# Optimization experiments

Measured on AMD Instinct MI355X. Metric: run time of the kernel, lower is better.

Reference implementation:

```python
"""Hybrid bidirectional encoder trunk with parallel head groups (Hymba-style).

Each layer: RMSNorm -> ONE combined input projection whose columns are split into
(a) a grouped-query attention group (16 q heads / 4 kv heads, head_dim 128, per-head
RMS-normalised q/k, 2-D axial rotary over a GRID_W-wide token grid, bidirectional,
swept in 128-query blocks) and (b) a short gated convolution group (B, C gates and a
centred depthwise width-3 convolution, 16 channel groups of 128). Each group output is
group-RMS-normalised, the two are concatenated and sent through ONE output projection,
then a residual add. Then RMSNorm -> squared-ReLU MLP (4*D_MODEL) -> residual add.
A final RMSNorm closes the trunk.

Inputs:  x_prompt (BATCH, SEQ, D_MODEL), x_sample (DEC_BATCH, DEC_SEQ, D_MODEL), weights.
Outputs: (y_prompt (BATCH, SEQ, D_MODEL), y_sample (DEC_BATCH, DEC_SEQ, D_MODEL)).
"""
import jax, jax.numpy as jnp
from jax import lax
import numpy as np

D_MODEL = 4096
BATCH = 4
SEQ = 4096
DEPTH = 1
DEC_BATCH = 2
DEC_SEQ = 4096

GRID_W = 64
HEAD_DIM = 128
N_Q_HEADS = 16
N_KV_HEADS = 4
ATTN_WIDTH = N_Q_HEADS * HEAD_DIM
KV_WIDTH = N_KV_HEADS * HEAD_DIM
CONV_WIDTH = D_MODEL - ATTN_WIDTH
CONV_GROUPS = 16
CONV_GROUP_DIM = CONV_WIDTH // CONV_GROUPS
CONV_K = 3
D_FF = 4 * D_MODEL
Q_BLOCK = 128
ROPE_THETA = 10000.0
ROPE_AXIS_DIM = HEAD_DIM // 2
EPS = 1e-6
IN_WIDTH = ATTN_WIDTH + 2 * KV_WIDTH + 3 * CONV_WIDTH


def rmsnorm(x, g):
    xf = x.astype(jnp.float32)
    xf = xf * lax.rsqrt(jnp.mean(xf * xf, axis=-1, keepdims=True) + EPS)
    return (xf * g.astype(jnp.float32)).astype(x.dtype)


def axial_rope_tables(seq_len):
    n_rows = seq_len // GRID_W
    row = jnp.repeat(jnp.arange(n_rows, dtype=jnp.float32), GRID_W)
    col = jnp.tile(jnp.arange(GRID_W, dtype=jnp.float32), n_rows)
    freqs = ROPE_THETA ** (-jnp.arange(0, ROPE_AXIS_DIM, 2, dtype=jnp.float32) / ROPE_AXIS_DIM)
    ang = jnp.stack([row[:, None] * freqs, col[:, None] * freqs], axis=1)
    return jnp.cos(ang), jnp.sin(ang)


def apply_axial_rope(x, cos, sin):
    b, s, h, d = x.shape
    xr = x.astype(jnp.float32).reshape(b, s, h, 2, 2, ROPE_AXIS_DIM // 2)
    x1 = xr[..., 0, :]
    x2 = xr[..., 1, :]
    c = cos[None, :, None]
    sn = sin[None, :, None]
    out = jnp.stack([x1 * c - x2 * sn, x2 * c + x1 * sn], axis=-2)
    return out.reshape(b, s, h, d).astype(x.dtype)


def blocked_gqa(q, k, v):
    b, s, hq, d = q.shape
    g = hq // N_KV_HEADS
    n_blk = s // Q_BLOCK
    scale = HEAD_DIM ** -0.5
    qb = q.reshape(b, n_blk, Q_BLOCK, N_KV_HEADS, g, d).transpose(1, 0, 2, 3, 4, 5)

    def one_block(qi):
        sc = jnp.einsum('bqkgd,bskd->bkgqs', qi, k, preferred_element_type=jnp.float32) * scale
        p = jax.nn.softmax(sc, axis=-1).astype(v.dtype)
        return jnp.einsum('bkgqs,bskd->bqkgd', p, v)

    out = lax.map(one_block, qb)
    return out.transpose(1, 0, 2, 3, 4, 5).reshape(b, s, hq * d)


def centred_depthwise_conv3(u, w):
    up = jnp.pad(u, ((0, 0), (1, 1), (0, 0)))
    return w[0] * up[:, :-2] + w[1] * up[:, 1:-1] + w[2] * up[:, 2:]


def hybrid_layer(x, cos, sin, w_in, q_norm, k_norm, conv_w, attn_grp_norm,
                 conv_grp_norm, w_out, mix_norm, mlp_norm, w_up, w_down):
    b, s, _ = x.shape
    h = rmsnorm(x, mix_norm)
    z = h @ w_in
    cuts = np.cumsum([ATTN_WIDTH, KV_WIDTH, KV_WIDTH, CONV_WIDTH, CONV_WIDTH]).tolist()
    q, k, v, bg, cg, u = jnp.split(z, cuts, axis=-1)

    q = rmsnorm(q.reshape(b, s, N_Q_HEADS, HEAD_DIM), q_norm)
    k = rmsnorm(k.reshape(b, s, N_KV_HEADS, HEAD_DIM), k_norm)
    v = v.reshape(b, s, N_KV_HEADS, HEAD_DIM)
    q = apply_axial_rope(q, cos, sin)
    k = apply_axial_rope(k, cos, sin)
    a = blocked_gqa(q, k, v)
    a = rmsnorm(a.reshape(b, s, N_Q_HEADS, HEAD_DIM),
                attn_grp_norm.reshape(N_Q_HEADS, HEAD_DIM)).reshape(b, s, ATTN_WIDTH)

    c = bg * centred_depthwise_conv3(cg * u, conv_w)
    c = rmsnorm(c.reshape(b, s, CONV_GROUPS, CONV_GROUP_DIM),
                conv_grp_norm.reshape(CONV_GROUPS, CONV_GROUP_DIM)).reshape(b, s, CONV_WIDTH)

    x = x + jnp.concatenate([a, c], axis=-1) @ w_out

    h2 = rmsnorm(x, mlp_norm)
    x = x + jnp.square(jax.nn.relu(h2 @ w_up)) @ w_down
    return x


def run_trunk(x, w_in, q_norm, k_norm, conv_w, attn_grp_norm, conv_grp_norm,
              w_out, mix_norm, mlp_norm, w_up, w_down, final_norm):
    cos, sin = axial_rope_tables(x.shape[1])
    for l in range(DEPTH):
        x = hybrid_layer(x, cos, sin, w_in[l], q_norm[l], k_norm[l], conv_w[l],
                         attn_grp_norm[l], conv_grp_norm[l], w_out[l], mix_norm[l],
                         mlp_norm[l], w_up[l], w_down[l])
    return rmsnorm(x, final_norm)


def setup_inputs(seed: int = 0) -> dict:
    key = jax.random.key(seed)
    ks = jax.random.split(key, 16)
    f32 = jnp.float32

    def gain(k, shape):
        return 1.0 + 0.02 * jax.random.normal(k, shape, f32)

    return {
        "x_prompt": jax.random.normal(ks[0], (BATCH, SEQ, D_MODEL), f32),
        "x_sample": jax.random.normal(ks[1], (DEC_BATCH, DEC_SEQ, D_MODEL), f32),
        "w_in": jax.random.normal(ks[2], (DEPTH, D_MODEL, IN_WIDTH), f32) * D_MODEL ** -0.5,
        "q_norm": gain(ks[3], (DEPTH, HEAD_DIM)),
        "k_norm": gain(ks[4], (DEPTH, HEAD_DIM)),
        "conv_w": jax.random.normal(ks[5], (DEPTH, CONV_K, CONV_WIDTH), f32) * CONV_K ** -0.5,
        "attn_grp_norm": gain(ks[6], (DEPTH, ATTN_WIDTH)),
        "conv_grp_norm": gain(ks[7], (DEPTH, CONV_WIDTH)),
        "w_out": jax.random.normal(ks[8], (DEPTH, D_MODEL, D_MODEL), f32) * D_MODEL ** -0.5,
        "mix_norm": gain(ks[9], (DEPTH, D_MODEL)),
        "mlp_norm": gain(ks[10], (DEPTH, D_MODEL)),
        "w_up": jax.random.normal(ks[11], (DEPTH, D_MODEL, D_FF), f32) * D_MODEL ** -0.5,
        "w_down": jax.random.normal(ks[12], (DEPTH, D_FF, D_MODEL), f32) * D_FF ** -0.5,
        "final_norm": gain(ks[13], (D_MODEL,)),
    }


def reference(x_prompt, x_sample, w_in, q_norm, k_norm, conv_w, attn_grp_norm,
              conv_grp_norm, w_out, mix_norm, mlp_norm, w_up, w_down, final_norm):
    y_prompt = run_trunk(x_prompt, w_in, q_norm, k_norm, conv_w, attn_grp_norm,
                         conv_grp_norm, w_out, mix_norm, mlp_norm, w_up, w_down, final_norm)
    y_sample = run_trunk(x_sample, w_in, q_norm, k_norm, conv_w, attn_grp_norm,
                         conv_grp_norm, w_out, mix_norm, mlp_norm, w_up, w_down, final_norm)
    return (y_prompt, y_sample)
```

## Files before the change

### kernel.hip

```cpp
#include <hip/hip_runtime.h>
#include <cstdio>
#include <cstdint>

#ifndef MK_PER_PHASE
#define MK_PER_PHASE 0
#endif

namespace pg8 {
#define PG8_LAS __attribute__((address_space(3)))
typedef unsigned short bf16_t;
typedef short bf16x8 __attribute__((ext_vector_type(8)));
typedef float f32x4 __attribute__((ext_vector_type(4)));
typedef unsigned u32x4 __attribute__((ext_vector_type(4)));
constexpr int BM = 256, BK = 64, HALF = 128, HTB = HALF * BK * 2, STAGE_BYTES = 8 * HTB, NXCD = 8, WGM = 8;

__host__ __device__ __forceinline__ int lds_byte(int r, int c) { const int st = (r >> 4) * 2 + (c >> 5), rr = r & 15, cc = c & 31, ob = rr * 64 + cc * 2; return st * 1024 + (ob ^ (((ob >> 9) & 1) << 5)); }
__host__ __device__ __forceinline__ void stage_rc(int b, int& R, int& C) { const int st = b / 1024, sb = b % 1024, swz = sb ^ (((sb >> 9) & 1) << 5); R = (st >> 1) * 16 + swz / 64; C = (st & 1) * 32 + (swz % 64) / 2; }
__host__ __device__ __forceinline__ int perm32(int rho) { const int n = rho >> 4, i = rho & 15; return 8 * (i >> 2) + 4 * n + (i & 3); }

struct Unit { int pm, pn; };
struct Gemm { const bf16_t* A; const bf16_t* Bt; int M, N, K; };

struct StaticOrder {
    int nM, nN, nwg, G, c;
    __host__ __device__ void init(int M, int N, int G_, int c_) { nM = M / BM; nN = N / BM; nwg = nM * nN; G = G_; c = c_; }
    __host__ __device__ bool next(int i, Unit& u) const {
        const long L = (long)i * G + c; if (L >= nwg) return false;
        int wgid = (int)L; { const int q = nwg / NXCD, r = nwg % NXCD, xcd = wgid % NXCD, off = wgid / NXCD; wgid = (xcd < r ? xcd * (q + 1) : r * (q + 1) + (xcd - r) * q) + off; }
        const int nig = WGM * nN, gid = wgid / nig, fm = gid * WGM, gsz = (nM - fm) < WGM ? (nM - fm) : WGM;
        u.pm = fm + ((wgid % nig) % gsz); u.pn = (wgid % nig) / gsz; return true;
    }
    __device__ __forceinline__ void a_ready(const Unit&) const {}
    __device__ __forceinline__ void done(const Unit&) const {}
};

__device__ __forceinline__ unsigned cvt_pk_bf16(float lo, float hi) { unsigned r; asm volatile("v_cvt_pk_bf16_f32 %0, %1, %2" : "=v"(r) : "v"(lo), "v"(hi)); return r; }

template <int ACT> struct EpiBf16 {
    static constexpr bool PERM = true, AFTER_DRAIN = false;
    bf16_t* O; int ldc;
    __device__ __forceinline__ void operator()(const f32x4 (&acc)[2][2][4][2], const Unit& u, int wr, int wc, int fr, int fq) const {
        const int row0 = u.pm * BM + wr * 64 + fr; const int col0 = u.pn * BM + wc * 32 + 8 * fq;
#pragma unroll
        for (int ai = 0; ai < 2; ++ai)
#pragma unroll
            for (int m = 0; m < 4; ++m) { bf16_t* rowp = O + (size_t)(row0 + ai * HALF + m * 16) * ldc + col0;
#pragma unroll
                for (int bj = 0; bj < 2; ++bj) { f32x4 v0 = acc[ai][bj][m][0], v1 = acc[ai][bj][m][1];
                    if (ACT == 1) {
#pragma unroll
                        for (int j = 0; j < 4; ++j) { const float a = fmaxf(v0[j], 0.f), b = fmaxf(v1[j], 0.f); v0[j] = a * a; v1[j] = b * b; } }
                    u32x4 w; w.x = cvt_pk_bf16(v0[0], v0[1]); w.y = cvt_pk_bf16(v0[2], v0[3]); w.z = cvt_pk_bf16(v1[0], v1[1]); w.w = cvt_pk_bf16(v1[2], v1[3]);
                    *(u32x4*)(rowp + bj * HALF) = w; } }
    }
};
struct EpiResF32 {
    static constexpr bool PERM = false, AFTER_DRAIN = false;
    const float* base0; const float* base1; int split_row; float* out; int ldc;
    __device__ __forceinline__ void operator()(const f32x4 (&acc)[2][2][4][2], const Unit& u, int wr, int wc, int fr, int fq) const {
        const int row0 = u.pm * BM + wr * 64 + fr, col0 = u.pn * BM + wc * 32 + 4 * fq;
        const float* bp = (u.pm * BM < split_row) ? base0 : base1;
#pragma unroll
        for (int ai = 0; ai < 2; ++ai)
#pragma unroll
            for (int m = 0; m < 4; ++m) { const size_t off = (size_t)(row0 + ai * HALF + m * 16) * ldc + col0;
#pragma unroll
                for (int bj = 0; bj < 2; ++bj)
#pragma unroll
                    for (int n = 0; n < 2; ++n) { const f32x4 bs = *(const f32x4*)(bp + off + bj * HALF + n * 16); *(f32x4*)(out + off + bj * HALF + n * 16) = bs + acc[ai][bj][m][n]; }
                asm volatile("" ::: "memory"); }
    }
};

template <class Epi, class Sched, bool ALIGN_EPI = false, bool SP2 = false>
__device__ __forceinline__ void gemm_phase(PG8_LAS unsigned char* lds, const Gemm g, const Sched& S, const Epi& E) {
    int tid = threadIdx.x; asm volatile("" : "+v"(tid));
    const int wid = __builtin_amdgcn_readfirstlane(tid >> 6), lane = tid & 63, wr = wid >> 2, wc = wid & 3, fr = lane & 15, fq = lane >> 4;
    const int K = g.K, nt = K / BK;
    unsigned voffA[2], voffB[2];
#pragma unroll
    for (int i = 0; i < 2; ++i) { int R, C; stage_rc(tid * 16 + i * 8192, R, C); const int Rb = Epi::PERM ? ((R & ~31) + perm32(R & 31)) : R;
        voffA[i] = (unsigned)(R * K + C) * 2u; voffB[i] = (unsigned)(Rb * K + C) * 2u; }
    const size_t kstep = (size_t)(BK * 2);
    const size_t hstep = (size_t)HALF * K * 2;
    const size_t tstep = 2 * hstep;
    const unsigned ldsw = (unsigned)wid * 1024u;
    const int aoff = lds_byte(wr * 64 + fr, fq * 8), boff = lds_byte(wc * 32 + fr, fq * 8);
#define PG8_SA(b, h) (((b) * 2 + (h)) * HTB)
#define PG8_SB(b, h) ((4 + (b) * 2 + (h)) * HTB)
#define PG8_STAGE(bufoff, gbase, voff) do { _Pragma("unroll") for (int _i = 0; _i < 2; ++_i) \
        __builtin_amdgcn_global_load_lds((const unsigned*)((const char*)(gbase) + (voff)[_i]), (PG8_LAS unsigned*)(lds + (bufoff) + ldsw + _i * 8192), 16, 0, 0); } while (0)
#define PG8_LDA(dst, b, h) do { _Pragma("unroll") for (int m = 0; m < 4; ++m) _Pragma("unroll") for (int k = 0; k < 2; ++k) dst[m][k] = *(const PG8_LAS bf16x8*)(lds + PG8_SA(b, h) + aoff + m * 2048 + k * 1024); } while (0)
#define PG8_LDB(dst, b, h) do { _Pragma("unroll") for (int n = 0; n < 2; ++n) _Pragma("unroll") for (int k = 0; k < 2; ++k) dst[n][k] = *(const PG8_LAS bf16x8*)(lds + PG8_SB(b, h) + boff + n * 2048 + k * 1024); } while (0)
#define PG8_MMA(ai, bj, At, Bt) do { __builtin_amdgcn_s_setprio(1); _Pragma("unroll") for (int m = 0; m < 4; ++m) _Pragma("unroll") for (int n = 0; n < 2; ++n) _Pragma("unroll") for (int k = 0; k < 2; ++k) \
        acc[ai][bj][m][n] = __builtin_amdgcn_mfma_f32_16x16x32_bf16(Bt[n][k], At[m][k], acc[ai][bj][m][n], 0, 0, 0); __builtin_amdgcn_s_setprio(0); } while (0)
#define PG8_WAIT_V(n) asm volatile("s_waitcnt vmcnt(" #n ")" ::: "memory")
#define PG8_WAIT_L(n) asm volatile("s_waitcnt lgkmcnt(" #n ")" ::: "memory")
#define PG8_BAR __builtin_amdgcn_s_barrier()
#define PG8_SCHED __builtin_amdgcn_sched_barrier(0)
    Unit cur, nxt; int ui = 0;
    if (!S.next(0, cur)) return;
    f32x4 acc[2][2][4][2];
#pragma unroll
    for (int a = 0; a < 2; ++a)
#pragma unroll
        for (int b = 0; b < 2; ++b)
#pragma unroll
            for (int m = 0; m < 4; ++m)
#pragma unroll
                for (int n = 0; n < 2; ++n) acc[a][b][m][n] = (f32x4){0.f, 0.f, 0.f, 0.f};
    bf16x8 At[4][2], B0[2][2], B1[2][2];
    const char* cA = (const char*)g.A + (size_t)cur.pm * tstep; const char* cB = (const char*)g.Bt + (size_t)cur.pn * tstep;
    S.a_ready(cur);
    if constexpr (SP2) {
        PG8_STAGE(PG8_SB(0, 0), cB, voffB); PG8_STAGE(PG8_SB(0, 1), cB + hstep, voffB); PG8_STAGE(PG8_SA(0, 0), cA, voffA); PG8_STAGE(PG8_SA(0, 1), cA + hstep, voffA);
        if (wr == 1) PG8_BAR;
        PG8_WAIT_V(2); PG8_BAR;
        PG8_STAGE(PG8_SB(1, 0), cB + kstep, voffB); PG8_STAGE(PG8_SA(1, 0), cA + kstep, voffA); PG8_STAGE(PG8_SB(1, 1), cB + hstep + kstep, voffB);
        PG8_WAIT_V(6); PG8_BAR;
    } else {
        PG8_STAGE(PG8_SB(0, 0), cB, voffB); PG8_STAGE(PG8_SA(0, 0), cA, voffA); PG8_STAGE(PG8_SB(0, 1), cB + hstep, voffB); PG8_STAGE(PG8_SA(0, 1), cA + hstep, voffA);
        if (wr == 1) PG8_BAR;
        PG8_WAIT_V(4); PG8_BAR;
        PG8_STAGE(PG8_SB(1, 0), cB + kstep, voffB); PG8_STAGE(PG8_SA(1, 0), cA + kstep, voffA); PG8_STAGE(PG8_SB(1, 1), cB + hstep + kstep, voffB);
        PG8_WAIT_V(6); PG8_BAR;
    }
    for (;;) {
        const bool has_next = S.next(ui + 1, nxt);
        const char* nA = has_next ? (const char*)g.A + (size_t)nxt.pm * tstep : cA; const char* nB = has_next ? (const char*)g.Bt + (size_t)nxt.pn * tstep : cB;
        for (int t = 0; t < nt; t += 2) {
            const bool last = (t == nt - 2);
            const char* a1 = cA + (size_t)(t + 1) * kstep;
            const char* a2 = last ? nA : cA + (size_t)(t + 2) * kstep; const char* b2 = last ? nB : cB + (size_t)(t + 2) * kstep;
            const char* a3 = a2 + kstep; const char* b3 = b2 + kstep;
            if (last && has_next) S.a_ready(nxt);
            if constexpr (SP2) {
            PG8_LDB(B0, 0, 0); PG8_LDB(B1, 0, 1); PG8_SCHED; PG8_LDA(At, 0, 0); PG8_STAGE(PG8_SA(1, 1), a1 + hstep, voffA);
            PG8_WAIT_V(8); PG8_WAIT_L(0); PG8_BAR; PG8_MMA(0, 0, At, B0); PG8_MMA(0, 1, At, B1); PG8_BAR; PG8_SCHED;
            PG8_LDA(At, 0, 1); PG8_STAGE(PG8_SB(0, 0), b2, voffB); PG8_STAGE(PG8_SB(0, 1), b2 + hstep, voffB); PG8_STAGE(PG8_SA(0, 0), a2, voffA);
            PG8_WAIT_V(8); PG8_WAIT_L(0); PG8_BAR; PG8_MMA(1, 0, At, B0); PG8_MMA(1, 1, At, B1); PG8_BAR; PG8_SCHED;
            PG8_LDB(B0, 1, 0); PG8_LDB(B1, 1, 1); PG8_SCHED; PG8_LDA(At, 1, 0); PG8_STAGE(PG8_SA(0, 1), a2 + hstep, voffA);
            PG8_WAIT_V(8); PG8_WAIT_L(0); PG8_BAR; PG8_MMA(0, 0, At, B0); PG8_MMA(0, 1, At, B1); PG8_BAR; PG8_SCHED;
            PG8_LDA(At, 1, 1); PG8_STAGE(PG8_SB(1, 0), b3, voffB); PG8_STAGE(PG8_SB(1, 1), b3 + hstep, voffB); PG8_STAGE(PG8_SA(1, 0), a3, voffA);
            PG8_WAIT_V(8); PG8_WAIT_L(0); PG8_BAR; PG8_MMA(1, 0, At, B0); PG8_MMA(1, 1, At, B1); PG8_BAR; PG8_SCHED;
            } else {
            PG8_LDB(B0, 0, 0); PG8_SCHED; PG8_LDA(At, 0, 0); PG8_STAGE(PG8_SA(1, 1), a1 + hstep, voffA);
            PG8_WAIT_L(8); PG8_BAR; PG8_WAIT_L(0); PG8_MMA(0, 0, At, B0); PG8_BAR; PG8_SCHED;
            PG8_LDB(B1, 0, 1); PG8_STAGE(PG8_SB(0, 0), b2, voffB);
            PG8_BAR; PG8_WAIT_L(0); PG8_MMA(0, 1, At, B1); PG8_BAR;
            PG8_LDA(At, 0, 1); PG8_STAGE(PG8_SA(0, 0), a2, voffA);
            PG8_BAR; PG8_WAIT_L(0); PG8_MMA(1, 0, At, B0); PG8_BAR; PG8_SCHED;
            PG8_STAGE(PG8_SB(0, 1), b2 + hstep, voffB);
            PG8_WAIT_V(6); PG8_BAR; PG8_MMA(1, 1, At, B1); PG8_BAR;
            PG8_LDB(B0, 1, 0); PG8_SCHED; PG8_LDA(At, 1, 0); PG8_STAGE(PG8_SA(0, 1), a2 + hstep, voffA);
            PG8_WAIT_L(8); PG8_BAR; PG8_WAIT_L(0); PG8_MMA(0, 0, At, B0); PG8_BAR; PG8_SCHED;
            PG8_LDB(B1, 1, 1); PG8_STAGE(PG8_SB(1, 0), b3, voffB);
            PG8_BAR; PG8_WAIT_L(0); PG8_MMA(0, 1, At, B1); PG8_BAR;
            PG8_LDA(At, 1, 1); PG8_STAGE(PG8_SA(1, 0), a3, voffA);
            PG8_BAR; PG8_WAIT_L(0); PG8_MMA(1, 0, At, B0); PG8_BAR; PG8_SCHED;
            PG8_STAGE(PG8_SB(1, 1), b3 + hstep, voffB);
            PG8_WAIT_V(6); PG8_BAR; PG8_MMA(1, 1, At, B1); PG8_BAR;
            }
        }
        if constexpr (ALIGN_EPI) { if (wr == 0) PG8_BAR; }
        if constexpr (!Epi::AFTER_DRAIN) { E(acc, cur, wr, wc, fr, fq); S.done(cur); }
        if (!has_next) break;
#pragma unroll
        for (int a = 0; a < 2; ++a)
#pragma unroll
            for (int b = 0; b < 2; ++b)
#pragma unroll
                for (int m = 0; m < 4; ++m)
#pragma unroll
                    for (int n = 0; n < 2; ++n) acc[a][b][m][n] = (f32x4){0.f, 0.f, 0.f, 0.f};
        cur = nxt; cA = nA; cB = nB; ++ui;
        if constexpr (ALIGN_EPI) { if (wr == 1) PG8_BAR; }
    }
    PG8_WAIT_V(0);
    if constexpr (!ALIGN_EPI) { if (wr == 0) PG8_BAR; }
    PG8_BAR;
#undef PG8_SA
#undef PG8_SB
#undef PG8_STAGE
#undef PG8_LDA
#undef PG8_LDB
#undef PG8_MMA
#undef PG8_WAIT_V
#undef PG8_WAIT_L
#undef PG8_BAR
#undef PG8_SCHED
}
}

#ifndef PG8_SP2
#define PG8_SP2 true
#endif
#ifndef PG8_ALIGN
#define PG8_ALIGN true
#endif

constexpr int DM = 4096, NROWS = 24576, NPROMPT = 16384, SEQ = 4096, NSEQ = 6;
constexpr int INW = 9216, ATTW = 2048, KVW = 512, CONVW = 2048, DFF = 16384, HD = 128, NQH = 16, NKVH = 4;
constexpr int ZC_Q = 0, ZC_K = 2048, ZC_V = 2560, ZC_B = 3072, ZC_C = 5120, ZC_U = 7168;
constexpr float EPS = 1e-6f;
constexpr int MLP_ROWS = 4096, NCHUNK = NROWS / MLP_ROWS;
constexpr int NPHASE = 6 + 2 * NCHUNK + 1;

constexpr size_t MiB = 1u << 20;
constexpr size_t WS_CTL = 0, CTL_ZERO_BYTES = 1 * MiB;
constexpr size_t WS_WIN = 1 * MiB;
constexpr size_t WS_WOUT = WS_WIN + (size_t)INW * DM * 2;
constexpr size_t WS_WUP = WS_WOUT + (size_t)DM * DM * 2;
constexpr size_t WS_WDN = WS_WUP + (size_t)DFF * DM * 2;
constexpr size_t WS_H = WS_WDN + (size_t)DM * DFF * 2;
constexpr size_t WS_Z = WS_H + (size_t)NROWS * DM * 2;
constexpr size_t WS_END = WS_Z + (size_t)NROWS * INW * 2;
constexpr int CW_BAR = 4096;

constexpr int RING_OFF = 0, RING_BYTES = 131072;
constexpr int LDSCTL_OFF = 139264, MISC_OFF = LDSCTL_OFF + 320;
constexpr int LDS_BYTES = 147456;
constexpr int NWAVES = 8;

#define GAS __attribute__((address_space(1)))
#define LAS __attribute__((address_space(3)))
typedef unsigned short bf16;
typedef unsigned v4u __attribute__((ext_vector_type(4)));
typedef unsigned v2u __attribute__((ext_vector_type(2)));
typedef float f32x4 __attribute__((ext_vector_type(4)));
typedef short bf16x8 __attribute__((ext_vector_type(8)));
#define LDS_WAIT() asm volatile("s_waitcnt lgkmcnt(0)" ::: "memory")
#define VM_WAIT() asm volatile("s_waitcnt vmcnt(0)" ::: "memory")
__device__ __forceinline__ unsigned f2bf(float f) { unsigned u = __builtin_bit_cast(unsigned, f); return (u + 0x7fffu + ((u >> 16) & 1u)) >> 16; }
__device__ __forceinline__ unsigned pk2(float lo, float hi) { return f2bf(lo) | (f2bf(hi) << 16); }
__device__ __forceinline__ float bflo(unsigned w) { return __builtin_bit_cast(float, w << 16); }
__device__ __forceinline__ float bfhi(unsigned w) { return __builtin_bit_cast(float, w & 0xffff0000u); }
__device__ __forceinline__ float bf2f(bf16 b) { return __builtin_bit_cast(float, ((unsigned)b) << 16); }

#define XB_TMO      128
#define XB_XCNT(j)  (256  + 64 * (j))
#define XB_XSUB(j)  (1280 + 64 * (j))
#define XB_XGEN(j)  (2304 + 64 * (j))
#define XB_TOP      3328
#define XB_TOPGEN   3392
#define XCD_BAR_WORDS 3456
#define XB_SPIN_CAP (1u << 18)

__device__ __forceinline__ unsigned xb_ld(unsigned* p)              { return __hip_atomic_load(p, __ATOMIC_RELAXED, __HIP_MEMORY_SCOPE_AGENT); }
__device__ __forceinline__ unsigned xb_add(unsigned* p, unsigned v) { return __hip_atomic_fetch_add(p, v, __ATOMIC_RELAXED, __HIP_MEMORY_SCOPE_AGENT); }
__device__ __forceinline__ unsigned xb_xcc_id() { return (unsigned)__builtin_amdgcn_s_getreg((3 << 11) | 20) & 0xFu; }
#define XB_SPIN(cond, bar) do { unsigned _sp = 0; while (cond) { __builtin_amdgcn_s_sleep(1); \
    if ((++_sp & 255u) == 0u) { if (xb_ld(&(bar)[XB_TMO])) break; if (_sp > XB_SPIN_CAP) { atomicAdd(&(bar)[XB_TMO], 1u); break; } } } } while (0)

struct XcdBarrier { unsigned* bar; unsigned x; volatile LAS unsigned* st; };

__device__ __forceinline__ XcdBarrier xcd_barrier_post(unsigned* bar, volatile LAS unsigned* st) {
    XcdBarrier b; b.bar = bar; b.x = xb_xcc_id(); b.st = st;
    if (threadIdx.x == 0) (void)xb_add(&bar[XB_XCNT(b.x)], 1u);
    return b;
}
__device__ __forceinline__ void xcd_barrier_complete(unsigned* bar, unsigned x, unsigned& nloc, unsigned& nx) {
    const unsigned G = gridDim.x * gridDim.y * gridDim.z;
    unsigned sum, cnt, mine, sp = 0u;
    for (;;) {
        sum = 0u; cnt = 0u; mine = 0u;
#pragma unroll
        for (unsigned j = 0; j < 16; ++j) { const unsigned c = xb_ld(&bar[XB_XCNT(j)]); sum += c; cnt += (c > 0u) ? 1u : 0u; }
        if (sum == G) { mine = xb_ld(&bar[XB_XCNT(x)]); break; }
        __builtin_amdgcn_s_sleep(1);
        if ((++sp & 255u) == 0u) { if (xb_ld(&bar[XB_TMO])) break; if (sp > XB_SPIN_CAP) { atomicAdd(&bar[XB_TMO], 1u); break; } }
    }
    nloc = mine > 0u ? mine : 1u; nx = cnt > 0u ? cnt : 1u;
}
__device__ __forceinline__ void xcd_barrier(const XcdBarrier& b) {
    asm volatile("s_waitcnt vmcnt(0)" ::: "memory");
    __syncthreads();
    if (threadIdx.x == 0) {
        unsigned* bar = b.bar;
        __builtin_amdgcn_s_waitcnt(0);
        unsigned nloc = b.st[0], nx = b.st[1];
        if (nloc == 0u) { xcd_barrier_complete(bar, b.x, nloc, nx); b.st[0] = nloc; b.st[1] = nx; }
        const unsigned old = xb_add(&bar[XB_XSUB(b.x)], 1u);
        const unsigned gen = old / nloc;
        if (old + 1u == (gen + 1u) * nloc) {
            __builtin_amdgcn_fence(__ATOMIC_RELEASE, "agent");
            asm volatile("s_waitcnt vmcnt(0)" ::: "memory");
            const unsigned og = xb_add(&bar[XB_TOP], 1u);
            const unsigned tg = og / nx;
            if (og + 1u == (tg + 1u) * nx) xb_add(&bar[XB_TOPGEN], 1u);
            else XB_SPIN(xb_ld(&bar[XB_TOPGEN]) == tg, bar);
            __builtin_amdgcn_fence(__ATOMIC_ACQUIRE, "agent");
            xb_add(&bar[XB_XGEN(b.x)], 1u);
            asm volatile("s_waitcnt vmcnt(0)" ::: "memory");
        } else {
            XB_SPIN(xb_ld(&bar[XB_XGEN(b.x)]) == gen, bar);
            __builtin_amdgcn_fence(__ATOMIC_ACQUIRE, "agent");
            asm volatile("s_waitcnt vmcnt(0)" ::: "memory");
        }
    }
    __syncthreads();
}

__device__ __forceinline__ float wave_sum(float v) {
#pragma unroll
    for (int o = 1; o < 64; o <<= 1) v += __shfl_xor(v, o);
    return v;
}
template <int K, int N> __device__ __forceinline__ void p0_transpose_item(const float* W, bf16* WT, int item, int lane) {
    constexpr int nblk = N / 64; const int kb = item / nblk, nb = item % nblk, k0 = 64 * kb, n0 = 64 * nb;
    const GAS float* src = (const GAS float*)W + (size_t)k0 * N + n0;
    float v[64];
#pragma unroll
    for (int t = 0; t < 64; ++t) v[t] = src[(unsigned)(t * N) + (unsigned)lane];
    GAS v4u* dst = (GAS v4u*)(WT + (size_t)(n0 + lane) * K + k0);
#pragma unroll
    for (int c = 0; c < 8; ++c) { v4u o; o.x = pk2(v[8 * c], v[8 * c + 1]); o.y = pk2(v[8 * c + 2], v[8 * c + 3]); o.z = pk2(v[8 * c + 4], v[8 * c + 5]); o.w = pk2(v[8 * c + 6], v[8 * c + 7]); dst[c] = o; }
}
__device__ __forceinline__ void rms_row_to_bf16(const float* xrow, const float* g, bf16* orow, int lane) {
    const GAS f32x4* xr = (const GAS f32x4*)xrow + lane;
    f32x4 v[16]; float s = 0.f;
#pragma unroll
    for (int j = 0; j < 16; ++j) { v[j] = xr[64 * j]; s += (v[j].x * v[j].x + v[j].y * v[j].y) + (v[j].z * v[j].z + v[j].w * v[j].w); }
    const float rs = 1.0f / sqrtf(wave_sum(s) * (1.f / DM) + EPS);
    const GAS f32x4* gr = (const GAS f32x4*)g + lane;
    GAS v2u* o8 = (GAS v2u*)orow + lane;
#pragma unroll
    for (int j = 0; j < 16; ++j) { const f32x4 gg = gr[64 * j]; v2u w; w.x = pk2(v[j].x * rs * gg.x, v[j].y * rs * gg.y); w.y = pk2(v[j].z * rs * gg.z, v[j].w * rs * gg.w); o8[64 * j] = w; }
}
__device__ __forceinline__ void rms_row_inplace(float* xrow, const float* g, int lane) {
    GAS f32x4* xr = (GAS f32x4*)xrow + lane;
    f32x4 v[16]; float s = 0.f;
#pragma unroll
    for (int j = 0; j < 16; ++j) { v[j] = xr[64 * j]; s += (v[j].x * v[j].x + v[j].y * v[j].y) + (v[j].z * v[j].z + v[j].w * v[j].w); }
    const float rs = 1.0f / sqrtf(wave_sum(s) * (1.f / DM) + EPS);
    const GAS f32x4* gr = (const GAS f32x4*)g + lane;
#pragma unroll
    for (int j = 0; j < 16; ++j) { const f32x4 gg = gr[64 * j]; xr[64 * j] = (v[j] * rs) * gg; }
}

__device__ __forceinline__ void rope_table_build(LAS float* cosT, LAS float* sinT, int tid) {
    for (int idx = tid; idx < 2048; idx += NWAVES * 64) { const int pos = idx >> 5, i = idx & 31;
        const float freq = exp2f(-(float)i * (13.287712379549449f / 32.0f)); float sn, cs; sincosf((float)pos * freq, &sn, &cs); cosT[idx] = cs; sinT[idx] = sn; }
}
__device__ __forceinline__ void qk_prep_row(bf16* Z, int row, const float* qn, const float* kn, const LAS float* cosT, const LAS float* sinT, int lane) {
    const int s = row & (SEQ - 1);
    const int d0 = (lane & 15) * 8, a = d0 >> 6, half = (d0 >> 5) & 1, i0 = d0 & 31, pos = a ? (s & 63) : (s >> 6);
    const f32x4 c0 = *(const LAS f32x4*)(cosT + pos * 32 + i0), c1 = *(const LAS f32x4*)(cosT + pos * 32 + i0 + 4);
    const f32x4 s0 = *(const LAS f32x4*)(sinT + pos * 32 + i0), s1 = *(const LAS f32x4*)(sinT + pos * 32 + i0 + 4);
    const float cs[8] = {c0.x, c0.y, c0.z, c0.w, c1.x, c1.y, c1.z, c1.w}, sn[8] = {s0.x, s0.y, s0.z, s0.w, s1.x, s1.y, s1.z, s1.w};
    const f32x4 gq0 = *(const GAS f32x4*)(qn + d0), gq1 = *(const GAS f32x4*)(qn + d0 + 4), gk0 = *(const GAS f32x4*)(kn + d0), gk1 = *(const GAS f32x4*)(kn + d0 + 4);
    GAS v4u* zr = (GAS v4u*)(Z + (size_t)row * INW) + lane;
    v4u w[5];
#pragma unroll
    for (int j = 0; j < 5; ++j) w[j] = zr[64 * j];
#pragma unroll
    for (int j = 0; j < 5; ++j) {
        float x[8] = {bflo(w[j].x), bfhi(w[j].x), bflo(w[j].y), bfhi(w[j].y), bflo(w[j].z), bfhi(w[j].z), bflo(w[j].w), bfhi(w[j].w)};
        float ss = 0.f;
#pragma unroll
        for (int e = 0; e < 8; ++e) ss += x[e] * x[e];
        ss += __shfl_xor(ss, 1); ss += __shfl_xor(ss, 2); ss += __shfl_xor(ss, 4); ss += __shfl_xor(ss, 8);
        const float rs = 1.0f / sqrtf(ss * (1.f / HD) + EPS);
        const bool isq = (j < 4);
        const f32x4 g0 = isq ? gq0 : gk0, g1 = isq ? gq1 : gk1;
        const float g[8] = {g0.x, g0.y, g0.z, g0.w, g1.x, g1.y, g1.z, g1.w};
        float y[8], o[8];
#pragma unroll
        for (int e = 0; e < 8; ++e) y[e] = x[e] * rs * g[e];
#pragma unroll
        for (int e = 0; e < 8; ++e) { const float p = __shfl_xor(y[e], 4); o[e] = half ? (y[e] * cs[e] + p * sn[e]) : (y[e] * cs[e] - p * sn[e]); }
        v4u r; r.x = pk2(o[0], o[1]); r.y = pk2(o[2], o[3]); r.z = pk2(o[4], o[5]); r.w = pk2(o[6], o[7]);
        zr[64 * j] = r;
    }
}
__device__ __forceinline__ void conv_item(const bf16* Z, bf16* AC, const float* cw, const float* gn, int item, int lane) {
    const int slab = item & 3, r0 = (item >> 2) * 16, ch = slab * 512 + lane * 8;
    float w0[8], w1[8], w2[8], gg[8];
#pragma unroll
    for (int j = 0; j < 8; ++j) { w0[j] = cw[ch + j]; w1[j] = cw[CONVW + ch + j]; w2[j] = cw[2 * CONVW + ch + j]; gg[j] = gn[ch + j]; }
    const int s0 = r0 & (SEQ - 1);
    float prev[8], cur[8], nxt[8];
    auto load_cu = [&](int row, float (&o)[8]) {
        const v4u c4 = *(const GAS v4u*)(Z + (size_t)row * INW + ZC_C + ch), u4 = *(const GAS v4u*)(Z + (size_t)row * INW + ZC_U + ch);
        o[0] = bflo(c4.x) * bflo(u4.x); o[1] = bfhi(c4.x) * bfhi(u4.x); o[2] = bflo(c4.y) * bflo(u4.y); o[3] = bfhi(c4.y) * bfhi(u4.y);
        o[4] = bflo(c4.z) * bflo(u4.z); o[5] = bfhi(c4.z) * bfhi(u4.z); o[6] = bflo(c4.w) * bflo(u4.w); o[7] = bfhi(c4.w) * bfhi(u4.w);
    };
    if (s0 > 0) load_cu(r0 - 1, prev); else {
#pragma unroll
        for (int j = 0; j < 8; ++j) prev[j] = 0.f; }
    load_cu(r0, cur);
    for (int t = 0; t < 16; ++t) {
        const int row = r0 + t;
        if (s0 + t + 1 < SEQ) load_cu(row + 1, nxt); else {
#pragma unroll
            for (int j = 0; j < 8; ++j) nxt[j] = 0.f; }
        const v4u b4 = *(const GAS v4u*)(Z + (size_t)row * INW + ZC_B + ch);
        float bgv[8] = {bflo(b4.x), bfhi(b4.x), bflo(b4.y), bfhi(b4.y), bflo(b4.z), bfhi(b4.z), bflo(b4.w), bfhi(b4.w)};
        float c[8]; float ss = 0.f;
#pragma unroll
        for (int j = 0; j < 8; ++j) { c[j] = bgv[j] * (w0[j] * prev[j] + w1[j] * cur[j] + w2[j] * nxt[j]); ss += c[j] * c[j]; }
        ss += __shfl_xor(ss, 1); ss += __shfl_xor(ss, 2); ss += __shfl_xor(ss, 4); ss += __shfl_xor(ss, 8);
        const float rs = 1.0f / sqrtf(ss * (1.f / 128.f) + EPS);
        v4u o; o.x = pk2(c[0] * rs * gg[0], c[1] * rs * gg[1]); o.y = pk2(c[2] * rs * gg[2], c[3] * rs * gg[3]);
        o.z = pk2(c[4] * rs * gg[4], c[5] * rs * gg[5]); o.w = pk2(c[6] * rs * gg[6], c[7] * rs * gg[7]);
        *(GAS v4u*)(AC + (size_t)row * DM + ATTW + ch) = o;
#pragma unroll
        for (int j = 0; j < 8; ++j) { prev[j] = cur[j]; cur[j] = nxt[j]; }
    }
}

namespace att {
constexpr int D = 128, NW = 8, QBLK = 32, KVBLK = 64;
constexpr float SCALE = 0.088388347648318440f;
constexpr float THR = 8.f;
constexpr int LDQ = INW, LDK = INW, LDO = DM;
constexpr size_t SHM_V = KVBLK * D * 2, SHM_K = KVBLK * D * 2, SHM_ATTN = 2 * SHM_V + 2 * SHM_K + NW * 64 * 4;
constexpr int O_STAGE_OFF = (int)SHM_ATTN, O_STAGE_ROW = 272, O_STAGE_WAVE = 32 * O_STAGE_ROW;
using s16x4  = __attribute__((ext_vector_type(4))) short;
using f32x16 = __attribute__((ext_vector_type(16))) float;
using u32x4  = __attribute__((ext_vector_type(4))) unsigned;
#define KSWZ(row, colB) ((row) * 256 + ((colB) ^ (((row) & 7) << 4)))
#define SBAR() __builtin_amdgcn_sched_barrier(0)
__device__ __forceinline__ int crow(int r, int hi) { return (r & 3) + 8 * (r >> 2) + 4 * hi; }
__device__ __forceinline__ unsigned cvtpk(float lo, float hi) { unsigned r; asm volatile("v_cvt_pk_bf16_f32 %0, %1, %2" : "=v"(r) : "v"(lo), "v"(hi)); return r; }

__device__ __forceinline__ void partialSM(f32x16& p0, f32x16& p1, float& m_reg, float& mn, float& alpha) {
  constexpr float C = SCALE * 1.4426950408889634f;
  float pmax = p0[0];
#pragma unroll
  for (int r = 1; r < 16; ++r) pmax = fmaxf(pmax, p0[r]);
#pragma unroll
  for (int r = 0; r < 16; ++r) pmax = fmaxf(pmax, p1[r]);
  { auto rr = __builtin_amdgcn_permlane32_swap(__float_as_uint(pmax), __float_as_uint(pmax), false, false);
    pmax = fmaxf(__uint_as_float(rr[0]), __uint_as_float(rr[1])); }
  if (__builtin_expect(__all(pmax - m_reg <= THR / SCALE), 1)) { mn = m_reg; alpha = 1.f; }
  else { mn = fmaxf(m_reg, pmax); alpha = __builtin_amdgcn_exp2f((m_reg - mn) * C); m_reg = mn; }
  float mnC = -mn * C;
#pragma unroll
  for (int r = 0; r < 16; ++r) p0[r] = fmaf(p0[r], C, mnC);
#pragma unroll
  for (int r = 0; r < 16; ++r) p1[r] = fmaf(p1[r], C, mnC);
#pragma unroll
  for (int r = 0; r < 16; ++r) p0[r] = __builtin_amdgcn_exp2f(p0[r]);
}
__device__ __forceinline__ void finishSM(f32x16& p0, f32x16& p1, float alpha, float& l_reg, bf16x8& pa0, bf16x8& pa1, bf16x8& pa2, bf16x8& pa3) {
#pragma unroll
  for (int r = 0; r < 16; ++r) p1[r] = __builtin_amdgcn_exp2f(p1[r]);
  float ps = 0;
#pragma unroll
  for (int r = 0; r < 16; ++r) ps += p0[r];
#pragma unroll
  for (int r = 0; r < 16; ++r) ps += p1[r];
  { auto rr = __builtin_amdgcn_permlane32_swap(__float_as_uint(ps), __float_as_uint(ps), false, false);
    ps = __uint_as_float(rr[0]) + __uint_as_float(rr[1]); }
  l_reg = l_reg * alpha + ps;
#define PK4(P, BASE, OUT) do { unsigned a0 = cvtpk(P[BASE + 0], P[BASE + 1]), a1 = cvtpk(P[BASE + 2], P[BASE + 3]);   \
    unsigned b0 = cvtpk(P[BASE + 4], P[BASE + 5]), b1 = cvtpk(P[BASE + 6], P[BASE + 7]);                              \
    auto r0 = __builtin_amdgcn_permlane32_swap(a0, b0, false, false); auto r1 = __builtin_amdgcn_permlane32_swap(a1, b1, false, false); \
    u32x4 w = {r0[0], r1[0], r0[1], r1[1]}; OUT = *reinterpret_cast<bf16x8*>(&w); } while (0)
  PK4(p0, 0, pa0); PK4(p0, 8, pa1); PK4(p1, 0, pa2); PK4(p1, 8, pa3);
#undef PK4
}
__device__ __forceinline__ void qkt(f32x16& p0, f32x16& p1, const char* Ks, const bf16x8* qr, int r32, int hi) {
  p0 = f32x16{}; p1 = f32x16{};
#pragma unroll
  for (int d0 = 0; d0 < 8; ++d0) { int cb = (d0 * 16 + hi * 8) * 2;
    bf16x8 b0 = *reinterpret_cast<const bf16x8*>(Ks + KSWZ(r32, cb));
    bf16x8 b1 = *reinterpret_cast<const bf16x8*>(Ks + KSWZ(32 + r32, cb));
    p0 = __builtin_amdgcn_mfma_f32_32x32x16_bf16(b0, qr[d0], p0, 0, 0, 0);
    p1 = __builtin_amdgcn_mfma_f32_32x32x16_bf16(b1, qr[d0], p1, 0, 0, 0); }
}
__device__ __forceinline__ int v_st(int k, int c) { const int kk = (k & ~0xC) | ((k & 4) << 1) | ((k & 8) >> 1); return ((kk >> 3) * 4 + (c >> 5)) * 512 + ((kk & 7) * 32 + (c & 31)) * 2; }
__device__ __forceinline__ int v_rd_base(int lane) { return ((lane & 3) << 3) | (((lane >> 2) & 3) << 6) | (((lane >> 4) & 1) << 5) | (((lane >> 5) & 1) << 8); }
constexpr int v_rd_off(int d0, int ks, int half) { return d0 * 512 + ks * 4096 + half * 2048; }
template <int OFF> __device__ __forceinline__ s16x4 tr_read(int vb) {
  s16x4 r; asm volatile("ds_read_b64_tr_b16 %0, %1 offset:%2" : "=&v"(r) : "v"(vb), "i"(OFF) : "memory"); return r;
}
template <int D0> __device__ __forceinline__ void pv_one(f32x16& od, int vb, bf16x8 pa0, bf16x8 pa1, bf16x8 pa2, bf16x8 pa3) {
  const s16x4 l0 = tr_read<v_rd_off(D0, 0, 0)>(vb), h0 = tr_read<v_rd_off(D0, 0, 1)>(vb), l1 = tr_read<v_rd_off(D0, 1, 0)>(vb), h1 = tr_read<v_rd_off(D0, 1, 1)>(vb);
  const s16x4 l2 = tr_read<v_rd_off(D0, 2, 0)>(vb), h2 = tr_read<v_rd_off(D0, 2, 1)>(vb), l3 = tr_read<v_rd_off(D0, 3, 0)>(vb), h3 = tr_read<v_rd_off(D0, 3, 1)>(vb);
  asm volatile("s_waitcnt lgkmcnt(0)" ::: "memory"); SBAR();
#define PK(L, H) (bf16x8){L[0], L[1], L[2], L[3], H[0], H[1], H[2], H[3]}
  od = __builtin_amdgcn_mfma_f32_32x32x16_bf16(pa0, PK(l0, h0), od, 0, 0, 0);
  od = __builtin_amdgcn_mfma_f32_32x32x16_bf16(pa1, PK(l1, h1), od, 0, 0, 0);
  od = __builtin_amdgcn_mfma_f32_32x32x16_bf16(pa2, PK(l2, h2), od, 0, 0, 0);
  od = __builtin_amdgcn_mfma_f32_32x32x16_bf16(pa3, PK(l3, h3), od, 0, 0, 0);
#undef PK
}
__device__ __forceinline__ void pv_d0(f32x16* o, int vb, bf16x8 pa0, bf16x8 pa1, bf16x8 pa2, bf16x8 pa3) {
  pv_one<0>(o[0], vb, pa0, pa1, pa2, pa3); pv_one<1>(o[1], vb, pa0, pa1, pa2, pa3); pv_one<2>(o[2], vb, pa0, pa1, pa2, pa3); pv_one<3>(o[3], vb, pa0, pa1, pa2, pa3);
}

__device__ __forceinline__ void attn_unit(const bf16* __restrict__ Qb, const bf16* __restrict__ Kh, const bf16* __restrict__ Vh,
                                          bf16* __restrict__ Ob, const float* __restrict__ gn, int seq, char* lds) {
  int tid = threadIdx.x; asm volatile("" : "+v"(tid));
  const int wid = tid >> 6, lane = tid & 63, r32 = lane & 31, hi = lane >> 5;
  char* V_lds = lds; char* K_lds = lds + 2 * SHM_V;
  float* ws = (float*)(lds + 2 * SHM_V + 2 * SHM_K) + wid * 64; float* li_l = ws; float* al_l = ws + 32;
  float m_reg = -1e30f, l_reg = 0; f32x16 o[4] = {}; bf16x8 qr[8];
  const bf16* Qw = Qb + (long)(wid * QBLK + r32) * LDQ + hi * 8;
#pragma unroll
  for (int d0 = 0; d0 < 8; ++d0) qr[d0] = *reinterpret_cast<const bf16x8*>(Qw + d0 * 16);
  const int sr = tid >> 4, sc = (tid & 15) * 8, vst0 = v_st(sr, sc), vst1 = v_st(32 + sr, sc);
  const int vb0 = (int)(uintptr_t)V_lds + v_rd_base(lane);
  struct { bf16x8 vs0, vs1, ks0, ks1; } sr_[2];
#define SLOAD(i, k0) do { sr_[i].vs0 = *reinterpret_cast<const bf16x8*>(&Vh[(long)((k0) + sr) * LDK + sc]); sr_[i].vs1 = *reinterpret_cast<const bf16x8*>(&Vh[(long)((k0) + 32 + sr) * LDK + sc]); \
    sr_[i].ks0 = *reinterpret_cast<const bf16x8*>(&Kh[(long)((k0) + sr) * LDK + sc]); sr_[i].ks1 = *reinterpret_cast<const bf16x8*>(&Kh[(long)((k0) + 32 + sr) * LDK + sc]); } while (0)
#define SWRITE(b, i) do { *(bf16x8*)(V_lds + (b) * SHM_V + vst0) = sr_[i].vs0;          \
    *(bf16x8*)(V_lds + (b) * SHM_V + vst1) = sr_[i].vs1; int kc = sc * 2;               \
    *(bf16x8*)(K_lds + (b) * SHM_K + KSWZ(sr, kc)) = sr_[i].ks0;                       \
    *(bf16x8*)(K_lds + (b) * SHM_K + KSWZ(32 + sr, kc)) = sr_[i].ks1; } while (0)
#define SWAIT() asm volatile("s_waitcnt vmcnt(4)" ::: "memory")
#define RESC(a) do { if (__any((a) < 1.f)) { if (hi == 0) al_l[r32] = (a); asm volatile("s_waitcnt lgkmcnt(0)" ::: "memory"); \
    _Pragma("unroll") for (int d = 0; d < 4; ++d) _Pragma("unroll") for (int r = 0; r < 16; ++r) o[d][r] *= al_l[crow(r, hi)]; } } while (0)
  f32x16 pA0, pA1, pB0, pB1; float mnA, mnB, alA, alB; bf16x8 pa0, pa1, pa2, pa3; const int NT = seq / KVBLK;
  constexpr int SE = 0, SO = 1;
  SLOAD(SE, 0); asm volatile("s_waitcnt vmcnt(0)" ::: "memory"); SWRITE(0, SE); __syncthreads();
  qkt(pA0, pA1, K_lds, qr, r32, hi); partialSM(pA0, pA1, m_reg, mnA, alA);
  SLOAD(SO, KVBLK); if (2 < NT) SLOAD(SE, 2 * KVBLK);
  SWAIT(); SWRITE(1, SO); __syncthreads();
  for (int j = 1; j + 1 < NT; j += 2) {
    SBAR(); qkt(pB0, pB1, K_lds + SHM_K, qr, r32, hi);
    finishSM(pA0, pA1, alA, l_reg, pa0, pa1, pa2, pa3); SBAR();
    SLOAD(SO, (j + 2) * KVBLK); SBAR();
    pv_d0(o, vb0, pa0, pa1, pa2, pa3); partialSM(pB0, pB1, m_reg, mnB, alB);
    __syncthreads(); SWAIT(); SWRITE(0, SE);
    RESC(alB); __syncthreads();
    SBAR(); qkt(pA0, pA1, K_lds, qr, r32, hi);
    finishSM(pB0, pB1, alB, l_reg, pa0, pa1, pa2, pa3); SBAR();
    if (j + 3 < NT) SLOAD(SE, (j + 3) * KVBLK); SBAR();
    pv_d0(o, vb0 + (int)SHM_V, pa0, pa1, pa2, pa3); partialSM(pA0, pA1, m_reg, mnA, alA);
    __syncthreads(); SWAIT(); SWRITE(1, SO);
    RESC(alA); __syncthreads();
  }
  SBAR(); qkt(pB0, pB1, K_lds + SHM_K, qr, r32, hi);
  finishSM(pA0, pA1, alA, l_reg, pa0, pa1, pa2, pa3); SBAR();
  pv_d0(o, vb0, pa0, pa1, pa2, pa3); partialSM(pB0, pB1, m_reg, mnB, alB);
  __syncthreads(); RESC(alB);
  finishSM(pB0, pB1, alB, l_reg, pa0, pa1, pa2, pa3); SBAR();
  pv_d0(o, vb0 + (int)SHM_V, pa0, pa1, pa2, pa3);
  if (hi == 0) li_l[r32] = l_reg; asm volatile("s_waitcnt lgkmcnt(0)" ::: "memory");
  int tz = threadIdx.x; asm volatile("" : "+v"(tz)); const int wid2 = tz >> 6, r32b = tz & 31, hib = (tz >> 5) & 1;
  float g4[4];
#pragma unroll
  for (int d0 = 0; d0 < 4; ++d0) g4[d0] = gn[d0 * 32 + r32b];
  char* stg = lds + O_STAGE_OFF + wid2 * O_STAGE_WAVE;
#pragma unroll
  for (int r = 0; r < 16; ++r) {
    const int orow = crow(r, hib); const float rl = __builtin_amdgcn_rcpf(li_l[orow]);
    float v[4]; float ss = 0.f;
#pragma unroll
    for (int d0 = 0; d0 < 4; ++d0) { v[d0] = o[d0][r] * rl; ss += v[d0] * v[d0]; }
    ss += __shfl_xor(ss, 1); ss += __shfl_xor(ss, 2); ss += __shfl_xor(ss, 4); ss += __shfl_xor(ss, 8); ss += __shfl_xor(ss, 16);
    const float rs = 1.0f / sqrtf(ss * (1.f / 128.f) + EPS);
#pragma unroll
    for (int d0 = 0; d0 < 4; ++d0) *(bf16*)(stg + orow * O_STAGE_ROW + (d0 * 32 + r32b) * 2) = (bf16)f2bf(v[d0] * rs * g4[d0]);
  }
  asm volatile("s_waitcnt lgkmcnt(0)" ::: "memory");
  { const int lz = tz & 63; bf16* Ow = Ob + (long)(wid2 * QBLK) * LDO + (lz & 15) * 8;
#pragma unroll
    for (int it = 0; it < 8; ++it) { const int row = it * 4 + (lz >> 4);
      *(u32x4*)(Ow + (long)row * LDO) = *(const u32x4*)(stg + row * O_STAGE_ROW + (lz & 15) * 16); } }
  __syncthreads();
#undef SLOAD
#undef SWRITE
#undef SWAIT
#undef RESC
}
}

struct Args { const float* in[14]; float* out; unsigned char* ws; int ph_lo, ph_hi; };
static_assert(sizeof(Args) == 14 * 8 + 8 + 8 + 8, "Args has no padding");

typedef const __attribute__((address_space(4))) Args* KArgs;
#define KARGS() KArgs A = (KArgs)__builtin_amdgcn_kernarg_segment_ptr(); asm volatile("" : "+s"(A))
#define WSP(off) ((unsigned char*)A->ws + (off))

__global__ void __launch_bounds__(NWAVES * 64, 2) fwd_kernel(Args args_unused) {
    extern __shared__ __attribute__((aligned(16))) unsigned char lds[];
    LAS unsigned char* L = (LAS unsigned char*)lds;
    const int tid = threadIdx.x, lane = tid & 63, wave = __builtin_amdgcn_readfirstlane(tid >> 6);
    const int G = gridDim.x, bx = blockIdx.x;
    const int vcu = (G % 8 == 0) ? (bx % 8) * (G / 8) + bx / 8 : bx;
    const int gw = vcu * NWAVES + wave, NGW = G * NWAVES;

    for (int u = tid; u < (LDS_BYTES - LDSCTL_OFF) / 4; u += NWAVES * 64) ((LAS unsigned*)(L + LDSCTL_OFF))[u] = 0u;
    __syncthreads();
#if MK_PER_PHASE
    int lo, hi; { KARGS(); lo = A->ph_lo; hi = A->ph_hi; }
#define GRID_BAR() do { } while (0)
#else
    constexpr int lo = 0, hi = NPHASE;
    XcdBarrier bar; { KARGS(); bar = xcd_barrier_post((unsigned*)WSP(WS_CTL) + CW_BAR, (volatile LAS unsigned*)(L + MISC_OFF) + 8); }
#define GRID_BAR() xcd_barrier(bar)
#endif
#define IN(k) (lo <= (k) && (k) < hi)
#define BOTH(k) (IN(k) && IN((k) + 1))

    if (IN(0)) {
        KARGS();
        const float* x_prompt = A->in[0]; const float* x_sample = A->in[1]; const float* w_in = A->in[2]; const float* w_out = A->in[8];
        const float* mix_norm = A->in[9]; const float* w_up = A->in[11]; const float* w_down = A->in[12];
        bf16* Win_t = (bf16*)WSP(WS_WIN); bf16* Wout_t = (bf16*)WSP(WS_WOUT); bf16* Wup_t = (bf16*)WSP(WS_WUP); bf16* Wdn_t = (bf16*)WSP(WS_WDN); bf16* H = (bf16*)WSP(WS_H);
        constexpr int I_IN = (DM / 64) * (INW / 64), I_OUT = (DM / 64) * (DM / 64), I_UP = (DM / 64) * (DFF / 64), I_DN = (DFF / 64) * (DM / 64);
        constexpr int NITEMS = I_IN + I_OUT + I_UP + I_DN;
        for (int it = gw; it < NITEMS; it += NGW) {
            int r = it;
            if (r < I_IN) { p0_transpose_item<DM, INW>(w_in, Win_t, r, lane); continue; } r -= I_IN;
            if (r < I_OUT) { p0_transpose_item<DM, DM>(w_out, Wout_t, r, lane); continue; } r -= I_OUT;
            if (r < I_UP) { p0_transpose_item<DM, DFF>(w_up, Wup_t, r, lane); continue; } r -= I_UP;
            p0_transpose_item<DFF, DM>(w_down, Wdn_t, r, lane);
        }
        for (int m = gw; m < NROWS; m += NGW) {
            const float* xr = (m < NPROMPT) ? x_prompt + (size_t)m * DM : x_sample + (size_t)(m - NPROMPT) * DM;
            rms_row_to_bf16(xr, mix_norm, H + (size_t)m * DM, lane);
        }
        if (BOTH(0)) GRID_BAR();
    }
    if (IN(1)) {
        KARGS();
        pg8::Gemm g{(const bf16*)WSP(WS_H), (const bf16*)WSP(WS_WIN), NROWS, INW, DM}; pg8::StaticOrder S; S.init(NROWS, INW, G, bx);
        pg8::EpiBf16<0> E{(bf16*)WSP(WS_Z), INW};
        pg8::gemm_phase<pg8::EpiBf16<0>, pg8::StaticOrder, PG8_ALIGN, PG8_SP2>(L + RING_OFF, g, S, E);
        if (BOTH(1)) GRID_BAR();
    }
    if (IN(2)) {
        KARGS();
        const float* q_norm = A->in[3]; const float* k_norm = A->in[4]; const float* conv_w = A->in[5]; const float* conv_gn = A->in[7];
        bf16* Z = (bf16*)WSP(WS_Z); bf16* AC = (bf16*)WSP(WS_H);
        LAS float* cosT = (LAS float*)(L + RING_OFF); LAS float* sinT = cosT + 2048;
        rope_table_build(cosT, sinT, tid); __syncthreads();
        for (int m = gw; m < NROWS; m += NGW) qk_prep_row(Z, m, q_norm, k_norm, cosT, sinT, lane);
        for (int it = gw; it < (NROWS / 16) * 4; it += NGW) conv_item(Z, AC, conv_w, conv_gn, it, lane);
        if (BOTH(2)) GRID_BAR();
    }
    if (IN(3)) {
        KARGS();
        const float* attn_gn = A->in[6]; const bf16* Z = (const bf16*)WSP(WS_Z); bf16* AC = (bf16*)WSP(WS_H);
        const bool x8 = (G % 8 == 0);
        const int nper = x8 ? G / 8 : G, x = x8 ? bx % 8 : 0, j0 = x8 ? bx / 8 : bx, ktot = x8 ? 3 * 64 : 24 * 64;
        for (int k = j0; k < ktot; k += nper) {
            const int pair = x + (x8 ? 8 : 1) * (k / 64), un = k % 64, sq = pair >> 2, kvh = pair & 3, qh = kvh * 4 + (un >> 4), qb = un & 15;
            const size_t r0 = (size_t)sq * SEQ;
            att::attn_unit(Z + (r0 + qb * 256) * INW + ZC_Q + qh * HD, Z + r0 * INW + ZC_K + kvh * HD, Z + r0 * INW + ZC_V + kvh * HD,
                           AC + (r0 + qb * 256) * DM + qh * HD, attn_gn + qh * HD, SEQ, (char*)lds + RING_OFF);
        }
        if (BOTH(3)) GRID_BAR();
    }
    if (IN(4)) {
        KARGS();
        pg8::Gemm g{(const bf16*)WSP(WS_H), (const bf16*)WSP(WS_WOUT), NROWS, DM, DM}; pg8::StaticOrder S; S.init(NROWS, DM, G, bx);
        pg8::EpiResF32 E{A->in[0], A->in[1] - (size_t)NPROMPT * DM, NPROMPT, A->out, DM};
        pg8::gemm_phase<pg8::EpiResF32, pg8::StaticOrder, PG8_ALIGN, PG8_SP2>(L + RING_OFF, g, S, E);
        if (BOTH(4)) GRID_BAR();
    }
    if (IN(5)) {
        KARGS();
        const float* mlp_norm = A->in[10]; const float* out = A->out; bf16* H = (bf16*)WSP(WS_H);
        for (int m = gw; m < NROWS; m += NGW) rms_row_to_bf16(out + (size_t)m * DM, mlp_norm, H + (size_t)m * DM, lane);
        if (BOTH(5)) GRID_BAR();
    }
    for (int c = 0; c < NCHUNK; ++c) {
        if (IN(6 + 2 * c)) {
            KARGS();
            pg8::Gemm g{(const bf16*)WSP(WS_H) + (size_t)c * MLP_ROWS * DM, (const bf16*)WSP(WS_WUP), MLP_ROWS, DFF, DM}; pg8::StaticOrder S; S.init(MLP_ROWS, DFF, G, bx);
            pg8::EpiBf16<1> E{(bf16*)WSP(WS_Z), DFF};
            pg8::gemm_phase<pg8::EpiBf16<1>, pg8::StaticOrder, PG8_ALIGN, PG8_SP2>(L + RING_OFF, g, S, E);
            if (BOTH(6 + 2 * c)) GRID_BAR();
        }
        if (IN(7 + 2 * c)) {
            KARGS();
            float* oc = A->out + (size_t)c * MLP_ROWS * DM;
            pg8::Gemm g{(const bf16*)WSP(WS_Z), (const bf16*)WSP(WS_WDN), MLP_ROWS, DM, DFF}; pg8::StaticOrder S; S.init(MLP_ROWS, DM, G, bx);
            pg8::EpiResF32 E{oc, oc, 0x7fffffff, oc, DM};
            pg8::gemm_phase<pg8::EpiResF32, pg8::StaticOrder, PG8_ALIGN, PG8_SP2>(L + RING_OFF, g, S, E);
            if (BOTH(7 + 2 * c)) GRID_BAR();
        }
    }
    if (IN(NPHASE - 1)) {
        KARGS();
        const float* final_norm = A->in[13]; float* out = A->out;
        for (int m = gw; m < NROWS; m += NGW) rms_row_inplace(out + (size_t)m * DM, final_norm, lane);
    }
#undef IN
#undef BOTH
}

extern "C" void kernel_launch(void* const* d_in, const int* in_sizes, int n_in, void* d_out, int out_size, void* d_ws, size_t ws_size, hipStream_t stream) {
    static int grid = 0;
    if (grid == 0) {
        if (n_in != 14 || out_size != NROWS * DM || ws_size < WS_END) { fprintf(stderr, "kernel_launch: shape/workspace mismatch (n_in %d out %d ws %zu need %zu)\n", n_in, out_size, ws_size, (size_t)WS_END); grid = -1; return; }
        int dev = 0, cus = 0, per_cu = 0;
        if (hipGetDevice(&dev) != hipSuccess || hipDeviceGetAttribute(&cus, hipDeviceAttributeMultiprocessorCount, dev) != hipSuccess) { grid = -1; return; }
        if (hipFuncSetAttribute((const void*)fwd_kernel, hipFuncAttributeMaxDynamicSharedMemorySize, LDS_BYTES) != hipSuccess) { grid = -1; return; }
        if (hipOccupancyMaxActiveBlocksPerMultiprocessor(&per_cu, (const void*)fwd_kernel, NWAVES * 64, LDS_BYTES) != hipSuccess || per_cu < 1)
            fprintf(stderr, "kernel_launch: occupancy query reports %d\n", per_cu);
        (void)hipGetLastError();
        grid = cus;
    }
    if (grid < 0) return;
    if (hipMemsetAsync((char*)d_ws + WS_CTL, 0, CTL_ZERO_BYTES, stream) != hipSuccess) return;
    Args a{};
    for (int i = 0; i < 14; ++i) a.in[i] = (const float*)d_in[i];
    a.out = (float*)d_out; a.ws = (unsigned char*)d_ws;
#if MK_PER_PHASE
    for (int p = 0; p < NPHASE; ++p) { a.ph_lo = p; a.ph_hi = p + 1; hipLaunchKernelGGL(fwd_kernel, dim3(grid), dim3(NWAVES * 64), LDS_BYTES, stream, a); }
#else
    a.ph_lo = 0; a.ph_hi = NPHASE;
    hipLaunchKernelGGL(fwd_kernel, dim3(grid), dim3(NWAVES * 64), LDS_BYTES, stream, a);
#endif
    const hipError_t le = hipPeekAtLastError();
    if (le != hipSuccess) fprintf(stderr, "kernel_launch: launch failed: %s\n", hipGetErrorName(le));
}
```

Measured before the change: 9.108 ms.

## Fuse MLP RMSNorm into out-projection epilogue and fold q prep into attention

The out-projection epilogue now adds the residual, stores the sum as a bf16 buffer and accumulates per-row sums of squares with atomics. This removes the separate MLP RMSNorm pass. The mlp_norm gain is folded into the transposed up-projection weights, and the inverse-RMS scale (squared, since the activation is squared ReLU) is applied in the up-GEMM epilogue. The down-GEMM epilogue reads the bf16 residual instead of the fp32 output. Q normalisation and rotary are moved into the attention unit's Q load, with a global rope table built in phase 0. K prep and the conv item are restructured to batch their loads. Carrying the residual in bf16 and relying on atomic row sums adds rounding and ordering risk. Optional debug repeat macros are added but are off by default.

```diff
diff --git a/kernel.hip b/kernel.hip
--- a/kernel.hip
+++ b/kernel.hip
@@ -69,6 +69,77 @@
 #pragma unroll
                     for (int n = 0; n < 2; ++n) { const f32x4 bs = *(const f32x4*)(bp + off + bj * HALF + n * 16); *(f32x4*)(out + off + bj * HALF + n * 16) = bs + acc[ai][bj][m][n]; }
                 asm volatile("" ::: "memory"); }
+    }
+};
+
+struct EpiX1 {
+    static constexpr bool PERM = true, AFTER_DRAIN = false;
+    const float* base0; const float* base1; int split_row; bf16_t* xb; float* rowss; int ldc;
+    __device__ __forceinline__ void operator()(const f32x4 (&acc)[2][2][4][2], const Unit& u, int wr, int wc, int fr, int fq) const {
+        const int row0 = u.pm * BM + wr * 64 + fr, col0 = u.pn * BM + wc * 32 + 8 * fq;
+        const float* bp = (u.pm * BM < split_row) ? base0 : base1;
+#pragma unroll
+        for (int ai = 0; ai < 2; ++ai)
+#pragma unroll
+            for (int mm = 0; mm < 2; ++mm) { f32x4 xv[2][2][2]; float ss[2] = {0.f, 0.f};
+#pragma unroll
+                for (int m2 = 0; m2 < 2; ++m2)
+#pragma unroll
+                    for (int bj = 0; bj < 2; ++bj) { const size_t off = (size_t)(row0 + ai * HALF + (mm * 2 + m2) * 16) * ldc + col0 + bj * HALF;
+                        xv[m2][bj][0] = *(const f32x4*)(bp + off); xv[m2][bj][1] = *(const f32x4*)(bp + off + 4); }
+#pragma unroll
+                for (int m2 = 0; m2 < 2; ++m2) { const int m = mm * 2 + m2, row = row0 + ai * HALF + m * 16;
+#pragma unroll
+                    for (int bj = 0; bj < 2; ++bj) { const f32x4 x0 = xv[m2][bj][0] + acc[ai][bj][m][0], x1 = xv[m2][bj][1] + acc[ai][bj][m][1];
+                        ss[m2] += (x0[0] * x0[0] + x0[1] * x0[1]) + (x0[2] * x0[2] + x0[3] * x0[3]) + (x1[0] * x1[0] + x1[1] * x1[1]) + (x1[2] * x1[2] + x1[3] * x1[3]);
+                        u32x4 w; w.x = cvt_pk_bf16(x0[0], x0[1]); w.y = cvt_pk_bf16(x0[2], x0[3]); w.z = cvt_pk_bf16(x1[0], x1[1]); w.w = cvt_pk_bf16(x1[2], x1[3]);
+                        *(u32x4*)(xb + (size_t)row * ldc + col0 + bj * HALF) = w; }
+                    float s = ss[m2]; s += __shfl_xor(s, 16); s += __shfl_xor(s, 32);
+                    if (fq == 0) unsafeAtomicAdd(rowss + row, s); }
+                asm volatile("" ::: "memory"); }
+    }
+};
+struct EpiResB {
+    static constexpr bool PERM = true, AFTER_DRAIN = false;
+    const bf16_t* xb; float* out; int ldc;
+    __device__ __forceinline__ void operator()(const f32x4 (&acc)[2][2][4][2], const Unit& u, int wr, int wc, int fr, int fq) const {
+        const int row0 = u.pm * BM + wr * 64 + fr, col0 = u.pn * BM + wc * 32 + 8 * fq;
+#pragma unroll
+        for (int ai = 0; ai < 2; ++ai) { u32x4 xv[4][2];
+#pragma unroll
+            for (int m = 0; m < 4; ++m)
+#pragma unroll
+                for (int bj = 0; bj < 2; ++bj) xv[m][bj] = *(const u32x4*)(xb + (size_t)(row0 + ai * HALF + m * 16) * ldc + col0 + bj * HALF);
+#pragma unroll
+            for (int m = 0; m < 4; ++m)
+#pragma unroll
+                for (int bj = 0; bj < 2; ++bj) { const u32x4 w = xv[m][bj]; float* op = out + (size_t)(row0 + ai * HALF + m * 16) * ldc + col0 + bj * HALF;
+                    const f32x4 r0 = {__builtin_bit_cast(float, w.x << 16), __builtin_bit_cast(float, w.x & 0xffff0000u), __builtin_bit_cast(float, w.y << 16), __builtin_bit_cast(float, w.y & 0xffff0000u)};
+                    const f32x4 r1 = {__builtin_bit_cast(float, w.z << 16), __builtin_bit_cast(float, w.z & 0xffff0000u), __builtin_bit_cast(float, w.w << 16), __builtin_bit_cast(float, w.w & 0xffff0000u)};
+                    *(f32x4*)op = r0 + acc[ai][bj][m][0]; *(f32x4*)(op + 4) = r1 + acc[ai][bj][m][1]; }
+            asm volatile("" ::: "memory"); }
+    }
+};
+struct EpiUp {
+    static constexpr bool PERM = true, AFTER_DRAIN = false;
+    bf16_t* O; int ldc; const float* rowss; float inv_d, eps;
+    __device__ __forceinline__ void operator()(const f32x4 (&acc)[2][2][4][2], const Unit& u, int wr, int wc, int fr, int fq) const {
+        const int row0 = u.pm * BM + wr * 64 + fr; const int col0 = u.pn * BM + wc * 32 + 8 * fq;
+        float sc[2][4];
+#pragma unroll
+        for (int ai = 0; ai < 2; ++ai)
+#pragma unroll
+            for (int m = 0; m < 4; ++m) sc[ai][m] = __hip_atomic_load(rowss + row0 + ai * HALF + m * 16, __ATOMIC_RELAXED, __HIP_MEMORY_SCOPE_AGENT);
+#pragma unroll
+        for (int ai = 0; ai < 2; ++ai)
+#pragma unroll
+            for (int m = 0; m < 4; ++m) { bf16_t* rowp = O + (size_t)(row0 + ai * HALF + m * 16) * ldc + col0; const float s = 1.0f / (sc[ai][m] * inv_d + eps);
+#pragma unroll
+                for (int bj = 0; bj < 2; ++bj) { f32x4 v0 = acc[ai][bj][m][0], v1 = acc[ai][bj][m][1];
+#pragma unroll
+                    for (int j = 0; j < 4; ++j) { const float a = fmaxf(v0[j], 0.f), b = fmaxf(v1[j], 0.f); v0[j] = a * a * s; v1[j] = b * b * s; }
+                    u32x4 w; w.x = cvt_pk_bf16(v0[0], v0[1]); w.y = cvt_pk_bf16(v0[2], v0[3]); w.z = cvt_pk_bf16(v1[0], v1[1]); w.w = cvt_pk_bf16(v1[2], v1[3]);
+                    *(u32x4*)(rowp + bj * HALF) = w; } }
     }
 };
 
@@ -216,6 +287,9 @@
 constexpr size_t WS_Z = WS_H + (size_t)NROWS * DM * 2;
 constexpr size_t WS_END = WS_Z + (size_t)NROWS * INW * 2;
 constexpr int CW_BAR = 4096;
+constexpr size_t WS_ROWSS1 = 128 * 1024;
+constexpr size_t WS_H2 = WS_Z + 128 * MiB;
+constexpr size_t WS_ROPE = 512 * 1024;
 
 constexpr int RING_OFF = 0, RING_BYTES = 131072;
 constexpr int LDSCTL_OFF = 139264, MISC_OFF = LDSCTL_OFF + 320;
@@ -306,12 +380,15 @@
     for (int o = 1; o < 64; o <<= 1) v += __shfl_xor(v, o);
     return v;
 }
-template <int K, int N> __device__ __forceinline__ void p0_transpose_item(const float* W, bf16* WT, int item, int lane) {
+template <int K, int N> __device__ __forceinline__ void p0_transpose_item(const float* W, bf16* WT, int item, int lane, const float* gk = nullptr) {
     constexpr int nblk = N / 64; const int kb = item / nblk, nb = item % nblk, k0 = 64 * kb, n0 = 64 * nb;
     const GAS float* src = (const GAS float*)W + (size_t)k0 * N + n0;
     float v[64];
 #pragma unroll
     for (int t = 0; t < 64; ++t) v[t] = src[(unsigned)(t * N) + (unsigned)lane];
+    if (gk) {
+#pragma unroll
+        for (int t = 0; t < 64; ++t) v[t] *= gk[k0 + t]; }
     GAS v4u* dst = (GAS v4u*)(WT + (size_t)(n0 + lane) * K + k0);
 #pragma unroll
     for (int c = 0; c < 8; ++c) { v4u o; o.x = pk2(v[8 * c], v[8 * c + 1]); o.y = pk2(v[8 * c + 2], v[8 * c + 3]); o.z = pk2(v[8 * c + 4], v[8 * c + 5]); o.w = pk2(v[8 * c + 6], v[8 * c + 7]); dst[c] = o; }
@@ -338,64 +415,60 @@
     for (int j = 0; j < 16; ++j) { const f32x4 gg = gr[64 * j]; xr[64 * j] = (v[j] * rs) * gg; }
 }
 
-__device__ __forceinline__ void rope_table_build(LAS float* cosT, LAS float* sinT, int tid) {
-    for (int idx = tid; idx < 2048; idx += NWAVES * 64) { const int pos = idx >> 5, i = idx & 31;
-        const float freq = exp2f(-(float)i * (13.287712379549449f / 32.0f)); float sn, cs; sincosf((float)pos * freq, &sn, &cs); cosT[idx] = cs; sinT[idx] = sn; }
-}
-__device__ __forceinline__ void qk_prep_row(bf16* Z, int row, const float* qn, const float* kn, const LAS float* cosT, const LAS float* sinT, int lane) {
-    const int s = row & (SEQ - 1);
-    const int d0 = (lane & 15) * 8, a = d0 >> 6, half = (d0 >> 5) & 1, i0 = d0 & 31, pos = a ? (s & 63) : (s >> 6);
-    const f32x4 c0 = *(const LAS f32x4*)(cosT + pos * 32 + i0), c1 = *(const LAS f32x4*)(cosT + pos * 32 + i0 + 4);
-    const f32x4 s0 = *(const LAS f32x4*)(sinT + pos * 32 + i0), s1 = *(const LAS f32x4*)(sinT + pos * 32 + i0 + 4);
-    const float cs[8] = {c0.x, c0.y, c0.z, c0.w, c1.x, c1.y, c1.z, c1.w}, sn[8] = {s0.x, s0.y, s0.z, s0.w, s1.x, s1.y, s1.z, s1.w};
-    const f32x4 gq0 = *(const GAS f32x4*)(qn + d0), gq1 = *(const GAS f32x4*)(qn + d0 + 4), gk0 = *(const GAS f32x4*)(kn + d0), gk1 = *(const GAS f32x4*)(kn + d0 + 4);
-    GAS v4u* zr = (GAS v4u*)(Z + (size_t)row * INW) + lane;
-    v4u w[5];
-#pragma unroll
-    for (int j = 0; j < 5; ++j) w[j] = zr[64 * j];
-#pragma unroll
-    for (int j = 0; j < 5; ++j) {
+__device__ __forceinline__ void rope_table_entry(float* T, int idx) {
+    const int pos = idx >> 5, i = idx & 31;
+    const float freq = exp2f(-(float)i * (13.287712379549449f / 32.0f)); float sn, cs; sincosf((float)pos * freq, &sn, &cs); T[idx] = cs; T[2048 + idx] = sn;
+}
+__device__ __forceinline__ void k_prep_rows4(bf16* Z, int row0, const float* kn, const float* T, int lane) {
+    const int d0 = (lane & 15) * 8, a = d0 >> 6, half = (d0 >> 5) & 1, i0 = d0 & 31;
+    const f32x4 g0 = *(const GAS f32x4*)(kn + d0), g1 = *(const GAS f32x4*)(kn + d0 + 4);
+    const float g[8] = {g0.x, g0.y, g0.z, g0.w, g1.x, g1.y, g1.z, g1.w};
+    v4u w[4];
+#pragma unroll
+    for (int j = 0; j < 4; ++j) w[j] = *((const GAS v4u*)(Z + (size_t)(row0 + j) * INW + ZC_K) + lane);
+#pragma unroll
+    for (int j = 0; j < 4; ++j) {
+        const int s = (row0 + j) & (SEQ - 1), pos = a ? (s & 63) : (s >> 6);
+        const f32x4 c0 = *(const GAS f32x4*)(T + pos * 32 + i0), c1 = *(const GAS f32x4*)(T + pos * 32 + i0 + 4);
+        const f32x4 s0 = *(const GAS f32x4*)(T + 2048 + pos * 32 + i0), s1 = *(const GAS f32x4*)(T + 2048 + pos * 32 + i0 + 4);
+        const float cs[8] = {c0.x, c0.y, c0.z, c0.w, c1.x, c1.y, c1.z, c1.w}, sn[8] = {s0.x, s0.y, s0.z, s0.w, s1.x, s1.y, s1.z, s1.w};
         float x[8] = {bflo(w[j].x), bfhi(w[j].x), bflo(w[j].y), bfhi(w[j].y), bflo(w[j].z), bfhi(w[j].z), bflo(w[j].w), bfhi(w[j].w)};
         float ss = 0.f;
 #pragma unroll
         for (int e = 0; e < 8; ++e) ss += x[e] * x[e];
         ss += __shfl_xor(ss, 1); ss += __shfl_xor(ss, 2); ss += __shfl_xor(ss, 4); ss += __shfl_xor(ss, 8);
         const float rs = 1.0f / sqrtf(ss * (1.f / HD) + EPS);
-        const bool isq = (j < 4);
-        const f32x4 g0 = isq ? gq0 : gk0, g1 = isq ? gq1 : gk1;
-        const float g[8] = {g0.x, g0.y, g0.z, g0.w, g1.x, g1.y, g1.z, g1.w};
         float y[8], o[8];
 #pragma unroll
         for (int e = 0; e < 8; ++e) y[e] = x[e] * rs * g[e];
 #pragma unroll
         for (int e = 0; e < 8; ++e) { const float p = __shfl_xor(y[e], 4); o[e] = half ? (y[e] * cs[e] + p * sn[e]) : (y[e] * cs[e] - p * sn[e]); }
         v4u r; r.x = pk2(o[0], o[1]); r.y = pk2(o[2], o[3]); r.z = pk2(o[4], o[5]); r.w = pk2(o[6], o[7]);
-        zr[64 * j] = r;
+        *((GAS v4u*)(Z + (size_t)(row0 + j) * INW + ZC_K) + lane) = r;
     }
 }
 __device__ __forceinline__ void conv_item(const bf16* Z, bf16* AC, const float* cw, const float* gn, int item, int lane) {
-    const int slab = item & 3, r0 = (item >> 2) * 16, ch = slab * 512 + lane * 8;
+    const int slab = item & 3, r0 = (item >> 2) * 8, ch = slab * 512 + lane * 8;
+    const int s0 = r0 & (SEQ - 1);
+    const GAS bf16* zc = (const GAS bf16*)Z + (size_t)r0 * INW + ch;
+    v4u cg[10], uu[10], bb[8];
+    const v4u zero4 = {0u, 0u, 0u, 0u};
+    if (s0 > 0) { cg[0] = *(const GAS v4u*)(zc - INW + ZC_C); uu[0] = *(const GAS v4u*)(zc - INW + ZC_U); } else { cg[0] = zero4; uu[0] = zero4; }
+#pragma unroll
+    for (int t = 0; t < 8; ++t) { cg[t + 1] = *(const GAS v4u*)(zc + (size_t)t * INW + ZC_C); uu[t + 1] = *(const GAS v4u*)(zc + (size_t)t * INW + ZC_U); bb[t] = *(const GAS v4u*)(zc + (size_t)t * INW + ZC_B); }
+    if (s0 + 8 < SEQ) { cg[9] = *(const GAS v4u*)(zc + (size_t)8 * INW + ZC_C); uu[9] = *(const GAS v4u*)(zc + (size_t)8 * INW + ZC_U); } else { cg[9] = zero4; uu[9] = zero4; }
     float w0[8], w1[8], w2[8], gg[8];
 #pragma unroll
     for (int j = 0; j < 8; ++j) { w0[j] = cw[ch + j]; w1[j] = cw[CONVW + ch + j]; w2[j] = cw[2 * CONVW + ch + j]; gg[j] = gn[ch + j]; }
-    const int s0 = r0 & (SEQ - 1);
     float prev[8], cur[8], nxt[8];
-    auto load_cu = [&](int row, float (&o)[8]) {
-        const v4u c4 = *(const GAS v4u*)(Z + (size_t)row * INW + ZC_C + ch), u4 = *(const GAS v4u*)(Z + (size_t)row * INW + ZC_U + ch);
-        o[0] = bflo(c4.x) * bflo(u4.x); o[1] = bfhi(c4.x) * bfhi(u4.x); o[2] = bflo(c4.y) * bflo(u4.y); o[3] = bfhi(c4.y) * bfhi(u4.y);
-        o[4] = bflo(c4.z) * bflo(u4.z); o[5] = bfhi(c4.z) * bfhi(u4.z); o[6] = bflo(c4.w) * bflo(u4.w); o[7] = bfhi(c4.w) * bfhi(u4.w);
-    };
-    if (s0 > 0) load_cu(r0 - 1, prev); else {
-#pragma unroll
-        for (int j = 0; j < 8; ++j) prev[j] = 0.f; }
-    load_cu(r0, cur);
-    for (int t = 0; t < 16; ++t) {
-        const int row = r0 + t;
-        if (s0 + t + 1 < SEQ) load_cu(row + 1, nxt); else {
-#pragma unroll
-            for (int j = 0; j < 8; ++j) nxt[j] = 0.f; }
-        const v4u b4 = *(const GAS v4u*)(Z + (size_t)row * INW + ZC_B + ch);
-        float bgv[8] = {bflo(b4.x), bfhi(b4.x), bflo(b4.y), bfhi(b4.y), bflo(b4.z), bfhi(b4.z), bflo(b4.w), bfhi(b4.w)};
+#define CU8(o, c4, u4) do { o[0] = bflo(c4.x) * bflo(u4.x); o[1] = bfhi(c4.x) * bfhi(u4.x); o[2] = bflo(c4.y) * bflo(u4.y); o[3] = bfhi(c4.y) * bfhi(u4.y); \
+        o[4] = bflo(c4.z) * bflo(u4.z); o[5] = bfhi(c4.z) * bfhi(u4.z); o[6] = bflo(c4.w) * bflo(u4.w); o[7] = bfhi(c4.w) * bfhi(u4.w); } while (0)
+    CU8(prev, cg[0], uu[0]); CU8(cur, cg[1], uu[1]);
+#pragma unroll
+    for (int t = 0; t < 8; ++t) {
+        CU8(nxt, cg[t + 2], uu[t + 2]);
+        const v4u b4 = bb[t];
+        const float bgv[8] = {bflo(b4.x), bfhi(b4.x), bflo(b4.y), bfhi(b4.y), bflo(b4.z), bfhi(b4.z), bflo(b4.w), bfhi(b4.w)};
         float c[8]; float ss = 0.f;
 #pragma unroll
         for (int j = 0; j < 8; ++j) { c[j] = bgv[j] * (w0[j] * prev[j] + w1[j] * cur[j] + w2[j] * nxt[j]); ss += c[j] * c[j]; }
@@ -403,10 +476,11 @@
         const float rs = 1.0f / sqrtf(ss * (1.f / 128.f) + EPS);
         v4u o; o.x = pk2(c[0] * rs * gg[0], c[1] * rs * gg[1]); o.y = pk2(c[2] * rs * gg[2], c[3] * rs * gg[3]);
         o.z = pk2(c[4] * rs * gg[4], c[5] * rs * gg[5]); o.w = pk2(c[6] * rs * gg[6], c[7] * rs * gg[7]);
-        *(GAS v4u*)(AC + (size_t)row * DM + ATTW + ch) = o;
+        *(GAS v4u*)(AC + (size_t)(r0 + t) * DM + ATTW + ch) = o;
 #pragma unroll
         for (int j = 0; j < 8; ++j) { prev[j] = cur[j]; cur[j] = nxt[j]; }
     }
+#undef CU8
 }
 
 namespace att {
@@ -492,15 +566,37 @@
 }
 
 __device__ __forceinline__ void attn_unit(const bf16* __restrict__ Qb, const bf16* __restrict__ Kh, const bf16* __restrict__ Vh,
-                                          bf16* __restrict__ Ob, const float* __restrict__ gn, int seq, char* lds) {
+                                          bf16* __restrict__ Ob, const float* __restrict__ gn, const float* __restrict__ qn, const float* __restrict__ T, int s0, int seq, char* lds) {
   int tid = threadIdx.x; asm volatile("" : "+v"(tid));
   const int wid = tid >> 6, lane = tid & 63, r32 = lane & 31, hi = lane >> 5;
   char* V_lds = lds; char* K_lds = lds + 2 * SHM_V;
   float* ws = (float*)(lds + 2 * SHM_V + 2 * SHM_K) + wid * 64; float* li_l = ws; float* al_l = ws + 32;
   float m_reg = -1e30f, l_reg = 0; f32x16 o[4] = {}; bf16x8 qr[8];
   const bf16* Qw = Qb + (long)(wid * QBLK + r32) * LDQ + hi * 8;
-#pragma unroll
-  for (int d0 = 0; d0 < 8; ++d0) qr[d0] = *reinterpret_cast<const bf16x8*>(Qw + d0 * 16);
+  {
+    float x[8][8]; float ss = 0.f;
+#pragma unroll
+    for (int d0 = 0; d0 < 8; ++d0) { const u32x4 w = *reinterpret_cast<const u32x4*>(Qw + d0 * 16);
+      x[d0][0] = bflo(w.x); x[d0][1] = bfhi(w.x); x[d0][2] = bflo(w.y); x[d0][3] = bfhi(w.y); x[d0][4] = bflo(w.z); x[d0][5] = bfhi(w.z); x[d0][6] = bflo(w.w); x[d0][7] = bfhi(w.w);
+#pragma unroll
+      for (int e = 0; e < 8; ++e) ss += x[d0][e] * x[d0][e]; }
+    ss += __shfl_xor(ss, 32);
+    const float rs = 1.0f / sqrtf(ss * (1.f / 128.f) + EPS);
+#pragma unroll
+    for (int d0 = 0; d0 < 8; ++d0) { const f32x4 g0 = *(const f32x4*)(qn + d0 * 16 + hi * 8), g1 = *(const f32x4*)(qn + d0 * 16 + hi * 8 + 4);
+      x[d0][0] *= rs * g0.x; x[d0][1] *= rs * g0.y; x[d0][2] *= rs * g0.z; x[d0][3] *= rs * g0.w; x[d0][4] *= rs * g1.x; x[d0][5] *= rs * g1.y; x[d0][6] *= rs * g1.z; x[d0][7] *= rs * g1.w; }
+    const int sp = s0 + wid * QBLK + r32;
+#pragma unroll
+    for (int a = 0; a < 2; ++a) { const int pos = a ? (sp & 63) : (sp >> 6);
+#pragma unroll
+      for (int b = 0; b < 2; ++b) { const int d1 = a * 4 + b, d2 = d1 + 2; const float* tp = T + pos * 32 + b * 16 + hi * 8;
+        const f32x4 c0 = *(const f32x4*)tp, c1 = *(const f32x4*)(tp + 4), z0 = *(const f32x4*)(tp + 2048), z1 = *(const f32x4*)(tp + 2052);
+        const float cs[8] = {c0.x, c0.y, c0.z, c0.w, c1.x, c1.y, c1.z, c1.w}, sn[8] = {z0.x, z0.y, z0.z, z0.w, z1.x, z1.y, z1.z, z1.w};
+#pragma unroll
+        for (int e = 0; e < 8; ++e) { const float y1 = x[d1][e], y2 = x[d2][e]; x[d1][e] = y1 * cs[e] - y2 * sn[e]; x[d2][e] = y2 * cs[e] + y1 * sn[e]; } } }
+#pragma unroll
+    for (int d0 = 0; d0 < 8; ++d0) { u32x4 w = {cvtpk(x[d0][0], x[d0][1]), cvtpk(x[d0][2], x[d0][3]), cvtpk(x[d0][4], x[d0][5]), cvtpk(x[d0][6], x[d0][7])}; qr[d0] = *reinterpret_cast<bf16x8*>(&w); }
+  }
   const int sr = tid >> 4, sc = (tid & 15) * 8, vst0 = v_st(sr, sc), vst1 = v_st(32 + sr, sc);
   const int vb0 = (int)(uintptr_t)V_lds + v_rd_base(lane);
   struct { bf16x8 vs0, vs1, ks0, ks1; } sr_[2];
@@ -594,13 +690,20 @@
     XcdBarrier bar; { KARGS(); bar = xcd_barrier_post((unsigned*)WSP(WS_CTL) + CW_BAR, (volatile LAS unsigned*)(L + MISC_OFF) + 8); }
 #define GRID_BAR() xcd_barrier(bar)
 #endif
+#ifndef DUP_MASK
+#define DUP_MASK 0u
+#endif
+#ifndef DUP_N
+#define DUP_N 1
+#endif
+#define NREP(k) (1 + (int)((DUP_MASK >> (k)) & 1u) * DUP_N)
 #define IN(k) (lo <= (k) && (k) < hi)
 #define BOTH(k) (IN(k) && IN((k) + 1))
 
-    if (IN(0)) {
+    if (IN(0)) for (int rep = 0; rep < NREP(0); ++rep) {
         KARGS();
         const float* x_prompt = A->in[0]; const float* x_sample = A->in[1]; const float* w_in = A->in[2]; const float* w_out = A->in[8];
-        const float* mix_norm = A->in[9]; const float* w_up = A->in[11]; const float* w_down = A->in[12];
+        const float* mix_norm = A->in[9]; const float* mlp_norm = A->in[10]; const float* w_up = A->in[11]; const float* w_down = A->in[12];
         bf16* Win_t = (bf16*)WSP(WS_WIN); bf16* Wout_t = (bf16*)WSP(WS_WOUT); bf16* Wup_t = (bf16*)WSP(WS_WUP); bf16* Wdn_t = (bf16*)WSP(WS_WDN); bf16* H = (bf16*)WSP(WS_H);
         constexpr int I_IN = (DM / 64) * (INW / 64), I_OUT = (DM / 64) * (DM / 64), I_UP = (DM / 64) * (DFF / 64), I_DN = (DFF / 64) * (DM / 64);
         constexpr int NITEMS = I_IN + I_OUT + I_UP + I_DN;
@@ -608,16 +711,17 @@
             int r = it;
             if (r < I_IN) { p0_transpose_item<DM, INW>(w_in, Win_t, r, lane); continue; } r -= I_IN;
             if (r < I_OUT) { p0_transpose_item<DM, DM>(w_out, Wout_t, r, lane); continue; } r -= I_OUT;
-            if (r < I_UP) { p0_transpose_item<DM, DFF>(w_up, Wup_t, r, lane); continue; } r -= I_UP;
+            if (r < I_UP) { p0_transpose_item<DM, DFF>(w_up, Wup_t, r, lane, mlp_norm); continue; } r -= I_UP;
             p0_transpose_item<DFF, DM>(w_down, Wdn_t, r, lane);
         }
+        if (gw < 32) rope_table_entry((float*)WSP(WS_ROPE), gw * 64 + lane);
         for (int m = gw; m < NROWS; m += NGW) {
             const float* xr = (m < NPROMPT) ? x_prompt + (size_t)m * DM : x_sample + (size_t)(m - NPROMPT) * DM;
             rms_row_to_bf16(xr, mix_norm, H + (size_t)m * DM, lane);
         }
         if (BOTH(0)) GRID_BAR();
     }
-    if (IN(1)) {
+    if (IN(1)) for (int rep = 0; rep < NREP(1); ++rep) {
         KARGS();
         pg8::Gemm g{(const bf16*)WSP(WS_H), (const bf16*)WSP(WS_WIN), NROWS, INW, DM}; pg8::StaticOrder S; S.init(NROWS, INW, G, bx);
         pg8::EpiBf16<0> E{(bf16*)WSP(WS_Z), INW};
@@ -626,60 +730,54 @@
     }
     if (IN(2)) {
         KARGS();
-        const float* q_norm = A->in[3]; const float* k_norm = A->in[4]; const float* conv_w = A->in[5]; const float* conv_gn = A->in[7];
+        const float* k_norm = A->in[4]; const float* conv_w = A->in[5]; const float* conv_gn = A->in[7];
         bf16* Z = (bf16*)WSP(WS_Z); bf16* AC = (bf16*)WSP(WS_H);
-        LAS float* cosT = (LAS float*)(L + RING_OFF); LAS float* sinT = cosT + 2048;
-        rope_table_build(cosT, sinT, tid); __syncthreads();
-        for (int m = gw; m < NROWS; m += NGW) qk_prep_row(Z, m, q_norm, k_norm, cosT, sinT, lane);
-        for (int it = gw; it < (NROWS / 16) * 4; it += NGW) conv_item(Z, AC, conv_w, conv_gn, it, lane);
+        const float* ropeT = (const float*)WSP(WS_ROPE);
+        for (int m = gw * 4; m < NROWS; m += NGW * 4) k_prep_rows4(Z, m, k_norm, ropeT, lane);
+        for (int rep = 0; rep < NREP(2); ++rep) for (int it = gw; it < (NROWS / 8) * 4; it += NGW) conv_item(Z, AC, conv_w, conv_gn, it, lane);
         if (BOTH(2)) GRID_BAR();
     }
-    if (IN(3)) {
+    if (IN(3)) for (int rep = 0; rep < NREP(3); ++rep) {
         KARGS();
-        const float* attn_gn = A->in[6]; const bf16* Z = (const bf16*)WSP(WS_Z); bf16* AC = (bf16*)WSP(WS_H);
+        const float* attn_gn = A->in[6]; const float* q_norm = A->in[3]; const float* ropeT = (const float*)WSP(WS_ROPE); const bf16* Z = (const bf16*)WSP(WS_Z); bf16* AC = (bf16*)WSP(WS_H);
         const bool x8 = (G % 8 == 0);
         const int nper = x8 ? G / 8 : G, x = x8 ? bx % 8 : 0, j0 = x8 ? bx / 8 : bx, ktot = x8 ? 3 * 64 : 24 * 64;
         for (int k = j0; k < ktot; k += nper) {
             const int pair = x + (x8 ? 8 : 1) * (k / 64), un = k % 64, sq = pair >> 2, kvh = pair & 3, qh = kvh * 4 + (un >> 4), qb = un & 15;
             const size_t r0 = (size_t)sq * SEQ;
             att::attn_unit(Z + (r0 + qb * 256) * INW + ZC_Q + qh * HD, Z + r0 * INW + ZC_K + kvh * HD, Z + r0 * INW + ZC_V + kvh * HD,
-                           AC + (r0 + qb * 256) * DM + qh * HD, attn_gn + qh * HD, SEQ, (char*)lds + RING_OFF);
+                           AC + (r0 + qb * 256) * DM + qh * HD, attn_gn + qh * HD, q_norm, ropeT, qb * 256, SEQ, (char*)lds + RING_OFF);
         }
         if (BOTH(3)) GRID_BAR();
     }
-    if (IN(4)) {
+    if (IN(4)) for (int rep = 0; rep < NREP(4); ++rep) {
         KARGS();
         pg8::Gemm g{(const bf16*)WSP(WS_H), (const bf16*)WSP(WS_WOUT), NROWS, DM, DM}; pg8::StaticOrder S; S.init(NROWS, DM, G, bx);
-        pg8::EpiResF32 E{A->in[0], A->in[1] - (size_t)NPROMPT * DM, NPROMPT, A->out, DM};
-        pg8::gemm_phase<pg8::EpiResF32, pg8::StaticOrder, PG8_ALIGN, PG8_SP2>(L + RING_OFF, g, S, E);
+        pg8::EpiX1 E{A->in[0], A->in[1] - (size_t)NPROMPT * DM, NPROMPT, (bf16*)WSP(WS_H2), (float*)WSP(WS_ROWSS1), DM};
+        pg8::gemm_phase<pg8::EpiX1, pg8::StaticOrder, PG8_ALIGN, PG8_SP2>(L + RING_OFF, g, S, E);
         if (BOTH(4)) GRID_BAR();
     }
-    if (IN(5)) {
-        KARGS();
-        const float* mlp_norm = A->in[10]; const float* out = A->out; bf16* H = (bf16*)WSP(WS_H);
-        for (int m = gw; m < NROWS; m += NGW) rms_row_to_bf16(out + (size_t)m * DM, mlp_norm, H + (size_t)m * DM, lane);
-        if (BOTH(5)) GRID_BAR();
-    }
     for (int c = 0; c < NCHUNK; ++c) {
-        if (IN(6 + 2 * c)) {
+        if (IN(6 + 2 * c)) for (int rep = 0; rep < NREP(6); ++rep) {
             KARGS();
-            pg8::Gemm g{(const bf16*)WSP(WS_H) + (size_t)c * MLP_ROWS * DM, (const bf16*)WSP(WS_WUP), MLP_ROWS, DFF, DM}; pg8::StaticOrder S; S.init(MLP_ROWS, DFF, G, bx);
-            pg8::EpiBf16<1> E{(bf16*)WSP(WS_Z), DFF};
-            pg8::gemm_phase<pg8::EpiBf16<1>, pg8::StaticOrder, PG8_ALIGN, PG8_SP2>(L + RING_OFF, g, S, E);
+            pg8::Gemm g{(const bf16*)WSP(WS_H2) + (size_t)c * MLP_ROWS * DM, (const bf16*)WSP(WS_WUP), MLP_ROWS, DFF, DM}; pg8::StaticOrder S; S.init(MLP_ROWS, DFF, G, bx);
+            pg8::EpiUp E{(bf16*)WSP(WS_Z), DFF, (const float*)WSP(WS_ROWSS1) + c * MLP_ROWS, 1.0f / DM, EPS};
+            pg8::gemm_phase<pg8::EpiUp, pg8::StaticOrder, PG8_ALIGN, PG8_SP2>(L + RING_OFF, g, S, E);
             if (BOTH(6 + 2 * c)) GRID_BAR();
         }
-        if (IN(7 + 2 * c)) {
+        if (IN(7 + 2 * c)) for (int rep = NREP(7) - 1; rep >= 0; --rep) {
             KARGS();
             float* oc = A->out + (size_t)c * MLP_ROWS * DM;
             pg8::Gemm g{(const bf16*)WSP(WS_Z), (const bf16*)WSP(WS_WDN), MLP_ROWS, DM, DFF}; pg8::StaticOrder S; S.init(MLP_ROWS, DM, G, bx);
-            pg8::EpiResF32 E{oc, oc, 0x7fffffff, oc, DM};
-            pg8::gemm_phase<pg8::EpiResF32, pg8::StaticOrder, PG8_ALIGN, PG8_SP2>(L + RING_OFF, g, S, E);
+            pg8::EpiResB E{(const bf16*)WSP(WS_H2) + (size_t)c * MLP_ROWS * DM, oc, DM};
+            pg8::gemm_phase<pg8::EpiResB, pg8::StaticOrder, PG8_ALIGN, PG8_SP2>(L + RING_OFF, g, S, E);
             if (BOTH(7 + 2 * c)) GRID_BAR();
         }
     }
     if (IN(NPHASE - 1)) {
         KARGS();
         const float* final_norm = A->in[13]; float* out = A->out;
+        for (int rep = 1; rep < NREP(8); ++rep) for (int m = gw; m < NROWS; m += NGW) rms_row_to_bf16(out + (size_t)m * DM, final_norm, (bf16*)WSP(WS_H) + (size_t)m * DM, lane);
         for (int m = gw; m < NROWS; m += NGW) rms_row_inplace(out + (size_t)m * DM, final_norm, lane);
     }
 #undef IN
```

New measurement: 8.955 ms. About the same (-1.7%).
